# Optimization experiments

Hardware: AMD Instinct MI355X
Metric: run time of the kernel (lower is better)

Reference implementation:

```python
"""Four layers of a hybrid post-norm (DeepNorm) decoder trunk.

Per layer:
  x <- LN1(alpha*x + 0.5*SwiGLU_1(x))                 macaron half-step FFN
  x <- LN2(alpha*x + Mix(x, mem))                     parallel gated token mixers
  x <- LN3(alpha*x + 0.5*SwiGLU_2(x))                 macaron half-step FFN
Mix: one combined input projection whose columns feed
  A) DSA sparse attention: relu multi-head indexer, top-k key selection, gathered MQA attention
     with a T5 relative-position bias (bias table shared by all layers),
  B) multi-head latent attention (low-rank q / kv latents, decoupled rotary key),
  C) 4-head cross-attention into 256 memory tokens,
  plus three per-channel sigmoid gates. Each branch is projected to D_MODEL, the branches are
  merged by their gates, then one output projection.
Inputs: x (BATCH, SEQ, D_MODEL), mem (BATCH, 256, D_MODEL), positions (BATCH, SEQ) int32.
Output: (BATCH, SEQ, D_MODEL).
"""
import math
import jax, jax.numpy as jnp
from jax import lax
import numpy as np

D_MODEL = 2048
BATCH = 8
SEQ = 2048
DEPTH = 4

MEM_LEN = 256
HEAD_DIM = 128
A_HEADS = 6
IDX_HEADS = 16
IDX_DIM = 64
TOPK_MAX = 256
B_HEADS = 6
Q_LORA = 512
KV_LORA = 512
NOPE_DIM = 128
ROPE_DIM = 64
V_DIM = 128
ROPE_THETA = 10000.0
C_HEADS = 4
N_BRANCH = 3
REL_BUCKETS = 32
REL_MAX_DIST = 128
D_FF = 5632
Q_BLOCK = 128
LN_EPS = 1e-5
RMS_EPS = 1e-6
DEEPNORM_ALPHA = (2 * DEPTH) ** 0.25
DEEPNORM_BETA = (8 * DEPTH) ** -0.25
A_WIDTH = A_HEADS * HEAD_DIM
B_WIDTH = B_HEADS * V_DIM
C_WIDTH = C_HEADS * HEAD_DIM
MIX_WIDTH = A_WIDTH + B_WIDTH + C_WIDTH
IN_SIZES = (A_WIDTH, HEAD_DIM, HEAD_DIM,
            IDX_HEADS * IDX_DIM, IDX_DIM, IDX_HEADS,
            Q_LORA, KV_LORA, ROPE_DIM,
            C_WIDTH,
            N_BRANCH * D_MODEL)
IN_COLS = sum(IN_SIZES)


def layer_norm(x, g, b):
    xf = x.astype(jnp.float32)
    mu = jnp.mean(xf, axis=-1, keepdims=True)
    var = jnp.mean(jnp.square(xf - mu), axis=-1, keepdims=True)
    return ((xf - mu) * lax.rsqrt(var + LN_EPS) * g + b).astype(x.dtype)


def rms_norm(x, g):
    xf = x.astype(jnp.float32)
    return (xf * lax.rsqrt(jnp.mean(jnp.square(xf), axis=-1, keepdims=True) + RMS_EPS) * g).astype(x.dtype)


def swiglu(x, w_up, w_down):
    gate, up = jnp.split(x @ w_up, 2, axis=-1)
    return (jax.nn.silu(gate) * up) @ w_down


def rope(x, cos, sin):
    x1, x2 = jnp.split(x, 2, axis=-1)
    cos = cos.astype(x.dtype)
    sin = sin.astype(x.dtype)
    return jnp.concatenate([x1 * cos - x2 * sin, x1 * sin + x2 * cos], axis=-1)


def rel_bucket(dist):
    n = jnp.maximum(dist, 0)
    max_exact = REL_BUCKETS // 2
    nf = jnp.maximum(n, 1).astype(jnp.float32)
    large = max_exact + (jnp.log(nf / max_exact) / math.log(REL_MAX_DIST / max_exact)
                         * (REL_BUCKETS - max_exact)).astype(jnp.int32)
    large = jnp.minimum(large, REL_BUCKETS - 1)
    return jnp.where(n < max_exact, n, large)


_gather_rows = jax.vmap(lambda arr, idx: arr[idx])


def dsa_attention(qa, ka, va, iq, ik, iw, pos, rel_bias):
    B, S = qa.shape[0], qa.shape[1]
    k_sel = min(TOPK_MAX, S // 4)
    n_blk = S // Q_BLOCK
    key_idx = jnp.arange(S)
    scale = HEAD_DIM ** -0.5

    def block(i):
        t0 = i * Q_BLOCK
        q = lax.dynamic_slice_in_dim(qa, t0, Q_BLOCK, axis=1)
        qi = lax.dynamic_slice_in_dim(iq, t0, Q_BLOCK, axis=1)
        wi = lax.dynamic_slice_in_dim(iw, t0, Q_BLOCK, axis=1)
        pq = lax.dynamic_slice_in_dim(pos, t0, Q_BLOCK, axis=1)
        tq = t0 + jnp.arange(Q_BLOCK)
        dots = jnp.einsum('bthd,bsd->bths', qi, ik)
        score = jnp.einsum('bth,bths->bts', wi, jax.nn.relu(dots)).astype(jnp.float32)
        causal = key_idx[None, :] <= tq[:, None]
        score = jnp.where(causal[None], score, -jnp.inf)
        _, sel = lax.top_k(score, k_sel)
        valid = sel <= tq[None, :, None]
        k_g = _gather_rows(ka, sel)
        v_g = _gather_rows(va, sel)
        p_g = _gather_rows(pos, sel)
        logits = jnp.einsum('bthd,btkd->bhtk', q, k_g).astype(jnp.float32) * scale
        bias = rel_bias[rel_bucket(pq[:, :, None] - p_g)]
        logits = logits + jnp.moveaxis(bias, -1, 1).astype(jnp.float32)
        logits = jnp.where(valid[:, None], logits, -jnp.inf)
        p = jax.nn.softmax(logits, axis=-1).astype(v_g.dtype)
        return jnp.einsum('bhtk,btkd->bthd', p, v_g)

    out = lax.map(block, jnp.arange(n_blk))
    return jnp.transpose(out, (1, 0, 2, 3, 4)).reshape(B, S, A_HEADS * HEAD_DIM)


def causal_block_attention(q, k, v, scale):
    B, S, H = q.shape[0], q.shape[1], q.shape[2]
    n_blk = S // Q_BLOCK
    key_idx = jnp.arange(S)

    def block(i):
        t0 = i * Q_BLOCK
        qb = lax.dynamic_slice_in_dim(q, t0, Q_BLOCK, axis=1)
        tq = t0 + jnp.arange(Q_BLOCK)
        logits = jnp.einsum('bthd,bshd->bhts', qb, k).astype(jnp.float32) * scale
        logits = jnp.where((key_idx[None, :] <= tq[:, None])[None, None], logits, -jnp.inf)
        p = jax.nn.softmax(logits, axis=-1).astype(v.dtype)
        return jnp.einsum('bhts,bshd->bthd', p, v)

    out = lax.map(block, jnp.arange(n_blk))
    return jnp.transpose(out, (1, 0, 2, 3, 4)).reshape(B, S, H * v.shape[-1])


def token_mixing(h, mem, pos, cos, sin, rel_bias, w_in, q_norm, kv_norm, w_uq, w_ukv,
                 w_mem_kv, w_branch, w_out):
    B, S, D = h.shape
    splits = [int(c) for c in np.cumsum(IN_SIZES)[:-1]]
    (a_q, a_k, a_v, i_q, i_k, i_w, b_cq, b_ckv, b_kr, c_q, gates) = jnp.split(h @ w_in, splits, axis=-1)

    o_a = dsa_attention(a_q.reshape(B, S, A_HEADS, HEAD_DIM), a_k, a_v,
                        i_q.reshape(B, S, IDX_HEADS, IDX_DIM), i_k,
                        i_w * (IDX_HEADS * IDX_DIM) ** -0.5, pos, rel_bias)

    q = (rms_norm(b_cq, q_norm) @ w_uq).reshape(B, S, B_HEADS, NOPE_DIM + ROPE_DIM)
    q_nope, q_rope = jnp.split(q, [NOPE_DIM], axis=-1)
    q_rope = rope(q_rope, cos[:, :, None, :], sin[:, :, None, :])
    kv = (rms_norm(b_ckv, kv_norm) @ w_ukv).reshape(B, S, B_HEADS, NOPE_DIM + V_DIM)
    k_nope, v_b = jnp.split(kv, [NOPE_DIM], axis=-1)
    k_rope = rope(b_kr, cos, sin)
    k_rope = jnp.broadcast_to(k_rope[:, :, None, :], (B, S, B_HEADS, ROPE_DIM))
    o_b = causal_block_attention(jnp.concatenate([q_nope, q_rope], axis=-1),
                                 jnp.concatenate([k_nope, k_rope], axis=-1),
                                 v_b, (NOPE_DIM + ROPE_DIM) ** -0.5)

    mk, mv = jnp.split((mem @ w_mem_kv).reshape(B, mem.shape[1], 2, C_HEADS, HEAD_DIM), 2, axis=2)
    mk, mv = mk[:, :, 0], mv[:, :, 0]
    logits = jnp.einsum('bthd,bmhd->bhtm', c_q.reshape(B, S, C_HEADS, HEAD_DIM), mk).astype(jnp.float32)
    p = jax.nn.softmax(logits * HEAD_DIM ** -0.5, axis=-1).astype(mv.dtype)
    o_c = jnp.einsum('bhtm,bmhd->bthd', p, mv).reshape(B, S, C_WIDTH)

    y = jnp.stack([o_a @ w_branch[:A_WIDTH],
                   o_b @ w_branch[A_WIDTH:A_WIDTH + B_WIDTH],
                   o_c @ w_branch[A_WIDTH + B_WIDTH:]], axis=-2)
    g = jax.nn.sigmoid(gates.reshape(B, S, N_BRANCH, D))
    return jnp.sum(g * y, axis=-2) @ w_out


def setup_inputs(seed: int = 0) -> dict:
    key = jax.random.key(seed)
    ks = jax.random.split(key, 20)

    def nrm(k, shape, scale):
        return jax.random.normal(k, shape, jnp.float32) * scale

    offset = jax.random.randint(ks[2], (BATCH, 1), 0, 1024, dtype=jnp.int32)
    positions = offset + jnp.arange(SEQ, dtype=jnp.int32)[None, :]
    beta = DEEPNORM_BETA
    return {
        'x': nrm(ks[0], (BATCH, SEQ, D_MODEL), 1.0),
        'mem': nrm(ks[1], (BATCH, MEM_LEN, D_MODEL), 1.0),
        'positions': positions,
        'rel_bias': nrm(ks[3], (REL_BUCKETS, A_HEADS), 0.5),
        'ln_g': 1.0 + nrm(ks[4], (DEPTH, 3, D_MODEL), 0.02),
        'ln_b': nrm(ks[5], (DEPTH, 3, D_MODEL), 0.02),
        'ffn1_up': nrm(ks[6], (DEPTH, D_MODEL, 2 * D_FF), D_MODEL ** -0.5),
        'ffn1_down': nrm(ks[7], (DEPTH, D_FF, D_MODEL), beta * D_FF ** -0.5),
        'w_in': nrm(ks[8], (DEPTH, D_MODEL, IN_COLS), D_MODEL ** -0.5),
        'q_norm': 1.0 + nrm(ks[9], (DEPTH, Q_LORA), 0.02),
        'kv_norm': 1.0 + nrm(ks[10], (DEPTH, KV_LORA), 0.02),
        'w_uq': nrm(ks[11], (DEPTH, Q_LORA, B_HEADS * (NOPE_DIM + ROPE_DIM)), Q_LORA ** -0.5),
        'w_ukv': nrm(ks[12], (DEPTH, KV_LORA, B_HEADS * (NOPE_DIM + V_DIM)), KV_LORA ** -0.5),
        'w_mem_kv': nrm(ks[13], (DEPTH, D_MODEL, 2 * C_WIDTH), D_MODEL ** -0.5),
        'w_branch': nrm(ks[14], (DEPTH, MIX_WIDTH, D_MODEL), beta * HEAD_DIM ** -0.5 * 0.5),
        'w_out': nrm(ks[15], (DEPTH, D_MODEL, D_MODEL), beta * D_MODEL ** -0.5),
        'ffn2_up': nrm(ks[16], (DEPTH, D_MODEL, 2 * D_FF), D_MODEL ** -0.5),
        'ffn2_down': nrm(ks[17], (DEPTH, D_FF, D_MODEL), beta * D_FF ** -0.5),
    }


def reference(x, mem, positions, rel_bias, ln_g, ln_b, ffn1_up, ffn1_down, w_in, q_norm, kv_norm,
              w_uq, w_ukv, w_mem_kv, w_branch, w_out, ffn2_up, ffn2_down):
    inv_freq = ROPE_THETA ** (-jnp.arange(0, ROPE_DIM, 2, dtype=jnp.float32) / ROPE_DIM)
    ang = positions.astype(jnp.float32)[..., None] * inv_freq
    cos, sin = jnp.cos(ang), jnp.sin(ang)
    for l in range(DEPTH):
        x = layer_norm(DEEPNORM_ALPHA * x + 0.5 * swiglu(x, ffn1_up[l], ffn1_down[l]), ln_g[l, 0], ln_b[l, 0])
        mix = token_mixing(x, mem, positions, cos, sin, rel_bias, w_in[l], q_norm[l], kv_norm[l],
                           w_uq[l], w_ukv[l], w_mem_kv[l], w_branch[l], w_out[l])
        x = layer_norm(DEEPNORM_ALPHA * x + mix, ln_g[l, 1], ln_b[l, 1])
        x = layer_norm(DEEPNORM_ALPHA * x + 0.5 * swiglu(x, ffn2_up[l], ffn2_down[l]), ln_g[l, 2], ln_b[l, 2])
    return x
```

## Files before the change

### kernel.hip

```cpp
#include <hip/hip_runtime.h>
#include <cstdio>
#include <cstdint>

#ifndef REP_UP
#define REP_UP 1
#endif
#ifndef REP_GA
#define REP_GA 1
#endif
#ifndef REP_PRO
#define REP_PRO 1
#endif
#ifndef REP_LN
#define REP_LN 1
#endif
#ifndef REP_BA
#define REP_BA 1
#endif
#ifndef REP_IDX
#define REP_IDX 1
#endif
#ifndef ONE_LAUNCH
#define ONE_LAUNCH 1
#endif

#define GAS __attribute__((address_space(1)))
#define LAS __attribute__((address_space(3)))
typedef _Float16 half_t;
typedef _Float16 h16x8 __attribute__((ext_vector_type(8)));
typedef _Float16 h16x4 __attribute__((ext_vector_type(4)));
typedef _Float16 h16x2 __attribute__((ext_vector_type(2)));
typedef float f32x4 __attribute__((ext_vector_type(4)));
typedef float f32x2 __attribute__((ext_vector_type(2)));
typedef unsigned u32x4 __attribute__((ext_vector_type(4)));
typedef unsigned u32x2 __attribute__((ext_vector_type(2)));
typedef int i32x4 __attribute__((ext_vector_type(4)));

constexpr int D = 2048, BATCH = 8, SEQ = 2048, M = BATCH * SEQ, DEPTH = 4, MEML = 256, HD = 128;
constexpr int A_HEADS = 6, IDX_HEADS = 16, IDX_DIM = 64, TOPK = 256, B_HEADS = 6, QL = 512, KVL = 512, NOPE = 128, ROPE = 64, VD = 128, C_HEADS = 4;
constexpr int DFF = 5632, IN_COLS = 9872, PROJ_LD = 9984;
constexpr int QB_LD = 1280, KVB_LD = 1536, LATN_LD = 1024;
constexpr float LN_EPS = 1e-5f, RMS_EPS = 1e-6f;
constexpr float ALPHA = 1.681792830507429f;
constexpr int PC_AQ = 0, PC_AK = 768, PC_AV = 896, PC_IQ = 1024, PC_IK = 2048, PC_KR = 2112, PC_IW = 2176, PC_CQL = 2304, PC_CKVL = 2816, PC_CQ = 3328, PC_GATES = 3840;
constexpr int NWAVES = 8, NTHREADS = 512;

constexpr size_t al256(size_t x) { return (x + 255) & ~(size_t)255; }
constexpr size_t WS_CTL = 0, CTL_ZERO_BYTES = 1u << 20;
constexpr size_t SZ_WUP = (size_t)2 * DFF * D * 2, SZ_WDN = (size_t)D * DFF * 2, SZ_WIN = (size_t)PROJ_LD * D * 2, SZ_WUQ = (size_t)QB_LD * QL * 2, SZ_WUKV = (size_t)KVB_LD * KVL * 2;
constexpr size_t SZ_WBR = (size_t)D * D * 2, SZ_WOUT = (size_t)D * D * 2;
constexpr size_t LW_UP1 = 0, LW_DN1 = LW_UP1 + SZ_WUP, LW_IN = LW_DN1 + SZ_WDN, LW_UQ = LW_IN + SZ_WIN, LW_UKV = LW_UQ + SZ_WUQ, LW_BR = LW_UKV + SZ_WUKV, LW_OUT = LW_BR + SZ_WBR,
                 LW_UP2 = LW_OUT + SZ_WOUT, LW_DN2 = LW_UP2 + SZ_WUP, LW_END = LW_DN2 + SZ_WDN;
constexpr size_t WS_W = CTL_ZERO_BYTES;
constexpr size_t WS_WMEM = WS_W + (size_t)DEPTH * LW_END;
constexpr size_t WS_X16 = WS_WMEM + (size_t)DEPTH * 1024 * D * 2;
constexpr size_t WS_R1 = WS_X16 + (size_t)M * D * 2;
constexpr size_t R1_PRELN = (size_t)M * DFF * 2;
constexpr size_t WS_OCAT = WS_R1 + (size_t)M * PROJ_LD * 2;
constexpr size_t WS_QB = WS_OCAT + (size_t)M * D * 2;
constexpr size_t WS_KVB = WS_QB + (size_t)M * QB_LD * 2;
constexpr size_t WS_LATN = WS_KVB + (size_t)M * KVB_LD * 2;
constexpr size_t WS_KROPE = WS_LATN + (size_t)M * LATN_LD * 2;
constexpr size_t WS_TMP = WS_KROPE + (size_t)M * ROPE * 2;
constexpr size_t WS_SEL = WS_TMP + (size_t)M * D * 4;
constexpr size_t WS_CS = WS_SEL + (size_t)M * TOPK * 2;
constexpr size_t WS_MEM16 = WS_CS + (size_t)M * 64 * 4;
constexpr size_t WS_MEMKV = WS_MEM16 + (size_t)BATCH * MEML * D * 2;
constexpr size_t WS_LUT = WS_MEMKV + (size_t)BATCH * MEML * 4096 * 2;
constexpr size_t WS_SELM = WS_LUT + 1024;
constexpr size_t WS_END = WS_SELM + (size_t)M * 32 * 8;
static_assert(R1_PRELN + (size_t)M * D * 4 <= (size_t)M * PROJ_LD * 2, "preLN fits behind h16");
static_assert(WS_W % 256 == 0 && LW_END % 256 == 0, "align");

constexpr int CW_BAR = 4096;

constexpr int RING_BYTES = 131072, LDSCTL_OFF = RING_BYTES, LDS_BYTES = 147456;

#define LDS_WAIT() asm volatile("s_waitcnt lgkmcnt(0)" ::: "memory")
#define VM_WAIT() asm volatile("s_waitcnt vmcnt(0)" ::: "memory")
__device__ __forceinline__ unsigned pkh(float lo, float hi) { h16x2 v; v.x = (half_t)lo; v.y = (half_t)hi; return __builtin_bit_cast(unsigned, v); }
__device__ __forceinline__ float wave_sum(float v) {
#pragma unroll
    for (int o = 1; o < 64; o <<= 1) v += __shfl_xor(v, o);
    return v;
}
__device__ __forceinline__ float wave_max(float v) {
#pragma unroll
    for (int o = 1; o < 64; o <<= 1) v = fmaxf(v, __shfl_xor(v, o));
    return v;
}
__device__ __forceinline__ float xshfl_f(float v, int mask, int lane) { return __builtin_bit_cast(float, __builtin_amdgcn_ds_bpermute((lane ^ mask) << 2, __builtin_bit_cast(int, v))); }
__device__ __forceinline__ int xshfl_i(int v, int mask, int lane) { return __builtin_amdgcn_ds_bpermute((lane ^ mask) << 2, v); }
__device__ __forceinline__ float fast_sigmoid(float x) { return __builtin_amdgcn_rcpf(1.0f + __builtin_amdgcn_exp2f(-1.4426950408889634f * x)); }

__device__ __forceinline__ int lane_id() { return (int)__builtin_amdgcn_mbcnt_hi(~0u, __builtin_amdgcn_mbcnt_lo(~0u, 0u)); }
#define XB_TMO      128
#define XB_XCNT(j)  (256  + 64 * (j))
#define XB_XSUB(j)  (1280 + 64 * (j))
#define XB_XGEN(j)  (2304 + 64 * (j))
#define XB_TOP      3328
#define XB_TOPGEN   3392
#define XCD_BAR_WORDS 3456
#define XB_SPIN_CAP (1u << 20)
__device__ __forceinline__ unsigned xb_ld(unsigned* p)              { return __hip_atomic_load(p, __ATOMIC_RELAXED, __HIP_MEMORY_SCOPE_AGENT); }
__device__ __forceinline__ unsigned xb_add(unsigned* p, unsigned v) { return __hip_atomic_fetch_add(p, v, __ATOMIC_RELAXED, __HIP_MEMORY_SCOPE_AGENT); }
__device__ __forceinline__ unsigned xb_xcc_id() { return (unsigned)__builtin_amdgcn_s_getreg((3 << 11) | 20) & 0xFu; }
#define XB_SPIN(cond, bar) do { unsigned _sp = 0; while (cond) { __builtin_amdgcn_s_sleep(1); \
    if ((++_sp & 255u) == 0u) { if (xb_ld(&(bar)[XB_TMO])) break; if (_sp > XB_SPIN_CAP) { atomicAdd(&(bar)[XB_TMO], 1u); break; } } } } while (0)
struct XcdBarrier { unsigned* bar; unsigned x; volatile LAS unsigned* st; int wave; };
#define xb_is_t0() (b.wave == 0 && __builtin_amdgcn_mbcnt_hi(~0u, __builtin_amdgcn_mbcnt_lo(~0u, 0u)) == 0u)
__device__ __forceinline__ XcdBarrier xcd_barrier_post(unsigned* bar, volatile LAS unsigned* st, int wave) {
    XcdBarrier b; b.bar = bar; b.x = xb_xcc_id(); b.st = st; b.wave = wave;
    if (xb_is_t0()) (void)xb_add(&bar[XB_XCNT(b.x)], 1u);
    return b;
}
__device__ __forceinline__ void xcd_barrier_complete(unsigned* bar, unsigned x, unsigned& nloc, unsigned& nx) {
    const unsigned G = gridDim.x * gridDim.y * gridDim.z;
    unsigned sum, cnt, mine, sp = 0u;
    for (;;) {
        sum = 0u; cnt = 0u; mine = 0u;
#pragma unroll
        for (unsigned j = 0; j < 16; ++j) { const unsigned c = xb_ld(&bar[XB_XCNT(j)]); sum += c; cnt += (c > 0u) ? 1u : 0u; mine = (j == x) ? c : mine; }
        if (sum == G) break;
        __builtin_amdgcn_s_sleep(1);
        if ((++sp & 255u) == 0u) { if (xb_ld(&bar[XB_TMO])) break; if (sp > XB_SPIN_CAP) { atomicAdd(&bar[XB_TMO], 1u); break; } }
    }
    nloc = mine > 0u ? mine : 1u; nx = cnt > 0u ? cnt : 1u;
}
__device__ __forceinline__ void xcd_barrier(const XcdBarrier& b) {
    asm volatile("s_waitcnt vmcnt(0)" ::: "memory");
    __syncthreads();
    if (xb_is_t0()) {
        unsigned* bar = b.bar;
        __builtin_amdgcn_s_waitcnt(0);
        const unsigned nloc = b.st[0], nx = b.st[1];
        const unsigned old = xb_add(&bar[XB_XSUB(b.x)], 1u);
        const unsigned gen = old / nloc;
        if (old + 1u == (gen + 1u) * nloc) {
            __builtin_amdgcn_fence(__ATOMIC_RELEASE, "agent");
            asm volatile("s_waitcnt vmcnt(0)" ::: "memory");
            const unsigned og = xb_add(&bar[XB_TOP], 1u);
            const unsigned tg = og / nx;
            if (og + 1u == (tg + 1u) * nx) xb_add(&bar[XB_TOPGEN], 1u);
            else XB_SPIN(xb_ld(&bar[XB_TOPGEN]) == tg, bar);
            __builtin_amdgcn_fence(__ATOMIC_ACQUIRE, "agent");
            xb_add(&bar[XB_XGEN(b.x)], 1u);
            asm volatile("s_waitcnt vmcnt(0)" ::: "memory");
        } else {
            XB_SPIN(xb_ld(&bar[XB_XGEN(b.x)]) == gen, bar);
            __builtin_amdgcn_fence(__ATOMIC_ACQUIRE, "agent");
            asm volatile("s_waitcnt vmcnt(0)" ::: "memory");
        }
    }
    __syncthreads();
}

namespace pg8 {
constexpr int BM = 256, BK = 64, HALF = 128, HTB = HALF * BK * 2, STAGE_BYTES = 8 * HTB, NXCD = 8, WGM = 8;
__host__ __device__ __forceinline__ int lds_byte(int r, int c) { const int st = (r >> 4) * 2 + (c >> 5), rr = r & 15, cc = c & 31, ob = rr * 64 + cc * 2; return st * 1024 + (ob ^ (((ob >> 9) & 1) << 5)); }
__host__ __device__ __forceinline__ void stage_rc(int b, int& R, int& C) { const int st = b / 1024, sb = b % 1024, swz = sb ^ (((sb >> 9) & 1) << 5); R = (st >> 1) * 16 + swz / 64; C = (st & 1) * 32 + (swz % 64) / 2; }
__host__ __device__ __forceinline__ int perm32(int rho) { const int n = rho >> 4, i = rho & 15; return 8 * (i >> 2) + 4 * n + (i & 3); }
struct Unit { int pm, pn; };
struct Gemm { const half_t* A; const half_t* Bt; int lda, ldb, K; };
struct StaticOrder {
    int nM, nN, nwg, G, c;
    __host__ __device__ void init(int M_, int N_, int G_, int c_) { nM = M_ / BM; nN = N_ / BM; nwg = nM * nN; G = G_; c = c_; }
    __host__ __device__ bool next(int i, Unit& u) const {
        const long L = (long)i * G + c; if (L >= nwg) return false;
        int wgid = (int)L; { const int q = nwg / NXCD, r = nwg % NXCD, xcd = wgid % NXCD, off = wgid / NXCD; wgid = (xcd < r ? xcd * (q + 1) : r * (q + 1) + (xcd - r) * q) + off; }
        const int nig = WGM * nN, gid = wgid / nig, fm = gid * WGM, gsz = (nM - fm) < WGM ? (nM - fm) : WGM;
        u.pm = fm + ((wgid % nig) % gsz); u.pn = (wgid % nig) / gsz; return true;
    }
};
template <class Epi>
__device__ __forceinline__ void gemm_phase(LAS unsigned char* lds, const Gemm g, const StaticOrder& S0, const Epi& E, int wave_) {
    StaticOrder S = S0; asm volatile("" : "+s"(S.c));
    int w_ = wave_; asm volatile("" : "+s"(w_)); int tid_ = w_ * 64 + lane_id(); asm volatile("" : "+v"(tid_));
    const int tid = tid_, wid = __builtin_amdgcn_readfirstlane(tid >> 6), lane = tid & 63, wr = wid >> 2, wc = wid & 3, fr = lane & 15, fq = lane >> 4;
    const int K = g.K, nt = K / BK;
    unsigned voffA[2], voffB[2];
#pragma unroll
    for (int i = 0; i < 2; ++i) { int R, C; stage_rc(tid * 16 + i * 8192, R, C); const int Rb = Epi::PERM ? ((R & ~31) + perm32(R & 31)) : R;
        voffA[i] = (unsigned)(R * g.lda + C) * 2u; voffB[i] = (unsigned)(Rb * g.ldb + C) * 2u; }
    const size_t kstep = (size_t)(BK * 2);
    const size_t hstepA = (size_t)HALF * g.lda * 2, hstepB = (size_t)HALF * g.ldb * 2;
    const size_t tstepA = 2 * hstepA, tstepB = 2 * hstepB;
    const unsigned ldsw = (unsigned)wid * 1024u;
    const int aoff = lds_byte(wr * 64 + fr, fq * 8), boff = lds_byte(wc * 32 + fr, fq * 8);
#define PG8_SA(b, h) (((b) * 2 + (h)) * HTB)
#define PG8_SB(b, h) ((4 + (b) * 2 + (h)) * HTB)
#define PG8_STAGE(bufoff, gbase, voff) do { _Pragma("unroll") for (int _i = 0; _i < 2; ++_i) \
        __builtin_amdgcn_global_load_lds((const unsigned*)((const char*)(gbase) + (voff)[_i]), (LAS unsigned*)(lds + (bufoff) + ldsw + _i * 8192), 16, 0, 0); } while (0)
#define PG8_LDA(dst, b, h) do { _Pragma("unroll") for (int m = 0; m < 4; ++m) _Pragma("unroll") for (int k = 0; k < 2; ++k) dst[m][k] = *(const LAS h16x8*)(lds + PG8_SA(b, h) + aoff + m * 2048 + k * 1024); } while (0)
#define PG8_LDB(dst, b, h) do { _Pragma("unroll") for (int n = 0; n < 2; ++n) _Pragma("unroll") for (int k = 0; k < 2; ++k) dst[n][k] = *(const LAS h16x8*)(lds + PG8_SB(b, h) + boff + n * 2048 + k * 1024); } while (0)
#define PG8_MMA(ai, bj, At, Bt) do { __builtin_amdgcn_s_setprio(1); _Pragma("unroll") for (int m = 0; m < 4; ++m) _Pragma("unroll") for (int n = 0; n < 2; ++n) _Pragma("unroll") for (int k = 0; k < 2; ++k) \
        acc[ai][bj][m][n] = __builtin_amdgcn_mfma_f32_16x16x32_f16(Bt[n][k], At[m][k], acc[ai][bj][m][n], 0, 0, 0); __builtin_amdgcn_s_setprio(0); } while (0)
#define PG8_WAIT_V(n) asm volatile("s_waitcnt vmcnt(" #n ")" ::: "memory")
#define PG8_WAIT_L(n) asm volatile("s_waitcnt lgkmcnt(" #n ")" ::: "memory")
#define PG8_BAR __builtin_amdgcn_s_barrier()
#define PG8_SCHED __builtin_amdgcn_sched_barrier(0)
    Unit cur, nxt; int ui = 0;
    if (!S.next(0, cur)) return;
    f32x4 acc[2][2][4][2];
#pragma unroll
    for (int a = 0; a < 2; ++a)
#pragma unroll
        for (int b = 0; b < 2; ++b)
#pragma unroll
            for (int m = 0; m < 4; ++m)
#pragma unroll
                for (int n = 0; n < 2; ++n) acc[a][b][m][n] = (f32x4){0.f, 0.f, 0.f, 0.f};
    h16x8 At[4][2], B0[2][2], B1[2][2];
    const char* cA = (const char*)g.A + (size_t)cur.pm * tstepA; const char* cB = (const char*)g.Bt + (size_t)cur.pn * tstepB;
    PG8_STAGE(PG8_SB(0, 0), cB, voffB); PG8_STAGE(PG8_SB(0, 1), cB + hstepB, voffB); PG8_STAGE(PG8_SA(0, 0), cA, voffA); PG8_STAGE(PG8_SA(0, 1), cA + hstepA, voffA);
    if (wr == 1) PG8_BAR;
    PG8_WAIT_V(2); PG8_BAR;
    PG8_STAGE(PG8_SB(1, 0), cB + kstep, voffB); PG8_STAGE(PG8_SA(1, 0), cA + kstep, voffA); PG8_STAGE(PG8_SB(1, 1), cB + hstepB + kstep, voffB);
    PG8_WAIT_V(6); PG8_BAR;
    for (;;) {
        const bool has_next = S.next(ui + 1, nxt);
        const char* nA = has_next ? (const char*)g.A + (size_t)nxt.pm * tstepA : cA; const char* nB = has_next ? (const char*)g.Bt + (size_t)nxt.pn * tstepB : cB;
        for (int t = 0; t < nt; t += 2) {
            const bool last = (t == nt - 2);
            const char* a1 = cA + (size_t)(t + 1) * kstep;
            const char* a2 = last ? nA : cA + (size_t)(t + 2) * kstep; const char* b2 = last ? nB : cB + (size_t)(t + 2) * kstep;
            const char* a3 = a2 + kstep; const char* b3 = b2 + kstep;
            E.mid(acc, cur, t, wr, wc, fr, fq);
            PG8_LDB(B0, 0, 0); PG8_LDB(B1, 0, 1); PG8_SCHED; PG8_LDA(At, 0, 0); PG8_STAGE(PG8_SA(1, 1), a1 + hstepA, voffA);
            PG8_WAIT_V(8); PG8_WAIT_L(0); PG8_BAR; PG8_MMA(0, 0, At, B0); PG8_MMA(0, 1, At, B1); PG8_BAR; PG8_SCHED;
            PG8_LDA(At, 0, 1); PG8_STAGE(PG8_SB(0, 0), b2, voffB); PG8_STAGE(PG8_SB(0, 1), b2 + hstepB, voffB); PG8_STAGE(PG8_SA(0, 0), a2, voffA);
            PG8_WAIT_V(8); PG8_WAIT_L(0); PG8_BAR; PG8_MMA(1, 0, At, B0); PG8_MMA(1, 1, At, B1); PG8_BAR; PG8_SCHED;
            PG8_LDB(B0, 1, 0); PG8_LDB(B1, 1, 1); PG8_SCHED; PG8_LDA(At, 1, 0); PG8_STAGE(PG8_SA(0, 1), a2 + hstepA, voffA);
            PG8_WAIT_V(8); PG8_WAIT_L(0); PG8_BAR; PG8_MMA(0, 0, At, B0); PG8_MMA(0, 1, At, B1); PG8_BAR; PG8_SCHED;
            PG8_LDA(At, 1, 1); PG8_STAGE(PG8_SB(1, 0), b3, voffB); PG8_STAGE(PG8_SB(1, 1), b3 + hstepB, voffB); PG8_STAGE(PG8_SA(1, 0), a3, voffA);
            PG8_WAIT_V(8); PG8_WAIT_L(0); PG8_BAR; PG8_MMA(1, 0, At, B0); PG8_MMA(1, 1, At, B1); PG8_BAR; PG8_SCHED;
        }
        if (wr == 0) PG8_BAR;
        E(acc, cur, wr, wc, fr, fq);
        if (!has_next) break;
#pragma unroll
        for (int a = 0; a < 2; ++a)
#pragma unroll
            for (int b = 0; b < 2; ++b)
#pragma unroll
                for (int m = 0; m < 4; ++m)
#pragma unroll
                    for (int n = 0; n < 2; ++n) acc[a][b][m][n] = (f32x4){0.f, 0.f, 0.f, 0.f};
        cur = nxt; cA = nA; cB = nB; ++ui;
        if (wr == 1) PG8_BAR;
    }
    PG8_WAIT_V(0);
    PG8_BAR;
#undef PG8_SA
#undef PG8_SB
#undef PG8_STAGE
#undef PG8_LDA
#undef PG8_LDB
#undef PG8_MMA
#undef PG8_WAIT_V
#undef PG8_WAIT_L
#undef PG8_BAR
#undef PG8_SCHED
}

typedef f32x4 Acc[2][2][4][2];
struct EpiBase { __device__ __forceinline__ void mid(Acc&, const Unit&, int, int, int, int, int) const {} };
struct EpiSwiglu : EpiBase {
    static constexpr bool PERM = true;
    half_t* H; int ldh;
    __device__ __forceinline__ void operator()(const Acc& acc, const Unit& u, int wr, int wc, int fr, int fq) const {
        const int row0 = u.pm * BM + wr * 64 + fr, col0 = u.pn * 128 + wc * 32 + 8 * fq;
#pragma unroll
        for (int ai = 0; ai < 2; ++ai)
#pragma unroll
            for (int m = 0; m < 4; ++m) {
                half_t* rowp = H + (size_t)(row0 + ai * HALF + m * 16) * ldh + col0;
                float o[8];
#pragma unroll
                for (int n = 0; n < 2; ++n)
#pragma unroll
                    for (int j = 0; j < 4; ++j) { const float gt = acc[ai][0][m][n][j], up = acc[ai][1][m][n][j]; o[n * 4 + j] = gt * fast_sigmoid(gt) * up; }
                u32x4 w; w.x = pkh(o[0], o[1]); w.y = pkh(o[2], o[3]); w.z = pkh(o[4], o[5]); w.w = pkh(o[6], o[7]);
                *(u32x4*)rowp = w;
            }
    }
};
struct EpiResid : EpiBase {
    static constexpr bool PERM = false;
    const float* X; float* O; float alpha, coef;
    __device__ __forceinline__ void operator()(const Acc& acc, const Unit& u, int wr, int wc, int fr, int fq) const {
        const int row0 = u.pm * BM + wr * 64 + fr, col0 = u.pn * BM + wc * 32 + 4 * fq;
#pragma unroll
        for (int ai = 0; ai < 2; ++ai)
#pragma unroll
            for (int m = 0; m < 4; ++m) { const size_t off = (size_t)(row0 + ai * HALF + m * 16) * D + col0;
#pragma unroll
                for (int bj = 0; bj < 2; ++bj)
#pragma unroll
                    for (int n = 0; n < 2; ++n) { const f32x4 xv = *(const f32x4*)(X + off + bj * HALF + n * 16);
                        *(f32x4*)(O + off + bj * HALF + n * 16) = xv * alpha + acc[ai][bj][m][n] * coef; }
                asm volatile("" ::: "memory"); }
    }
};
struct EpiH16 : EpiBase {
    static constexpr bool PERM = true;
    half_t* O; int ldc; int sig_from;
    __device__ __forceinline__ void operator()(const Acc& acc, const Unit& u, int wr, int wc, int fr, int fq) const {
        const int row0 = u.pm * BM + wr * 64 + fr, col0 = u.pn * BM + wc * 32 + 8 * fq;
        const bool sg = u.pn >= sig_from;
#pragma unroll
        for (int ai = 0; ai < 2; ++ai)
#pragma unroll
            for (int m = 0; m < 4; ++m) { half_t* rowp = O + (size_t)(row0 + ai * HALF + m * 16) * ldc + col0;
#pragma unroll
                for (int bj = 0; bj < 2; ++bj) { f32x4 v0 = acc[ai][bj][m][0], v1 = acc[ai][bj][m][1];
                    if (sg) {
#pragma unroll
                        for (int j = 0; j < 4; ++j) { v0[j] = fast_sigmoid(v0[j]); v1[j] = fast_sigmoid(v1[j]); } }
                    u32x4 w; w.x = pkh(v0[0], v0[1]); w.y = pkh(v0[2], v0[3]); w.z = pkh(v1[0], v1[1]); w.w = pkh(v1[2], v1[3]);
                    *(u32x4*)(rowp + bj * HALF) = w; } }
    }
};
template <int MODE> struct EpiBranch : EpiBase {
    static constexpr bool PERM = false;
    const half_t* G; int ldg; float* T; half_t* O;
    __device__ __forceinline__ void operator()(const Acc& acc, const Unit& u, int wr, int wc, int fr, int fq) const {
        const int row0 = u.pm * BM + wr * 64 + fr, col0 = u.pn * BM + wc * 32 + 4 * fq;
#pragma unroll
        for (int ai = 0; ai < 2; ++ai)
#pragma unroll
            for (int m = 0; m < 4; ++m) { const int row = row0 + ai * HALF + m * 16; const size_t off = (size_t)row * D + col0;
#pragma unroll
                for (int bj = 0; bj < 2; ++bj)
#pragma unroll
                    for (int n = 0; n < 2; ++n) { const int co = bj * HALF + n * 16;
                        const h16x4 gv = *(const h16x4*)(G + (size_t)row * ldg + col0 + co);
                        f32x4 v = acc[ai][bj][m][n]; v[0] *= (float)gv[0]; v[1] *= (float)gv[1]; v[2] *= (float)gv[2]; v[3] *= (float)gv[3];
                        if (MODE >= 1) v += *(const f32x4*)(T + off + co);
                        if (MODE <= 1) *(f32x4*)(T + off + co) = v;
                        else { u32x2 w; w.x = pkh(v[0], v[1]); w.y = pkh(v[2], v[3]); *(u32x2*)(O + off + co) = w; } }
                asm volatile("" ::: "memory"); }
    }
};
}

enum { PX_X16 = 0, PX_R1, PX_PRELN, PX_OCAT, PX_QB, PX_KVB, PX_LATN, PX_KROPE, PX_TMPF, PX_SEL, PX_CS, PX_MEMKV, PX_LUT, PX_SELM, PX_MEM16, PX_WMEM, PX_N };
enum { LWX_UP1 = 0, LWX_DN1, LWX_IN, LWX_UQ, LWX_UKV, LWX_BR, LWX_OUT, LWX_UP2, LWX_DN2, LWX_N };
struct Args { const void* in[18]; float* out; unsigned char* ws; unsigned char* p[PX_N]; unsigned char* lw[DEPTH][LWX_N]; int ph_lo, ph_hi; };
struct Frame {
    LAS unsigned char* lds;
    int tid, lane, wave, G, gw, NGW;
    unsigned char* ws;
};

__device__ __forceinline__ Frame make_frame(int wave) {
    extern __shared__ __attribute__((aligned(16))) unsigned char lds_raw[];
    Frame F; F.lds = (LAS unsigned char*)lds_raw; F.wave = __builtin_amdgcn_readfirstlane(wave); asm volatile("" : "+s"(F.wave)); F.lane = lane_id(); F.tid = F.wave * 64 + F.lane;
    F.G = gridDim.x; F.gw = blockIdx.x * NWAVES + F.wave; F.NGW = F.G * NWAVES; F.ws = nullptr; return F;
}
typedef const struct Args __attribute__((address_space(4))) CArgs;
__device__ __forceinline__ int map_col(int kind, int n, float& scale) {
    scale = 1.f;
    if (kind == 0) return n;
    if (kind == 1) { if (n < DFF) return 256 * (n >> 7) + (n & 127); const int q = n - DFF; return 256 * (q >> 7) + 128 + (q & 127); }
    if (n < 2112) return n;
    if (n < 2128) { scale = 1.0f / 32.0f; return n + 64; }
    if (n < 3152) return n + 176;
    if (n < 3216) return n - 1040;
    return n + 112;
}
__device__ __forceinline__ void transpose_item(const float* W, int K, int N, half_t* WT, int kind, LAS float* scr, int item, int lane) {
    const int nblk = (N + 31) / 32, kb = item / nblk, nb = item % nblk, k0 = 64 * kb, n0 = 32 * nb;
    const int nl = (n0 + (lane & 31) < N) ? n0 + (lane & 31) : N - 1;
#pragma unroll 8
    for (int i = 0; i < 32; ++i) { const int kk = 2 * i + (lane >> 5); scr[kk * 33 + (lane & 31)] = W[(size_t)(k0 + kk) * N + nl]; }
    LDS_WAIT(); asm volatile("" ::: "memory");
    const int c = lane & 7;
#pragma unroll
    for (int j = 0; j < 4; ++j) { const int nn = (lane >> 3) + 8 * j; const int n = n0 + nn;
        if (n < N) { float sc; const int dr = map_col(kind, n, sc); const LAS float* s = scr + (8 * c) * 33 + nn;
            u32x4 o; o.x = pkh(s[0 * 33] * sc, s[1 * 33] * sc); o.y = pkh(s[2 * 33] * sc, s[3 * 33] * sc); o.z = pkh(s[4 * 33] * sc, s[5 * 33] * sc); o.w = pkh(s[6 * 33] * sc, s[7 * 33] * sc);
            *(u32x4*)(WT + (size_t)dr * K + k0 + 8 * c) = o; } }
    LDS_WAIT(); asm volatile("" ::: "memory");
}
__device__ __forceinline__ void cvt_f32_to_h16(const float* src, half_t* dst, size_t n8, size_t i0, size_t stride) {
    for (size_t i = i0; i < n8; i += stride) { const f32x4 a = *(const f32x4*)(src + i * 8), b = *(const f32x4*)(src + i * 8 + 4);
        u32x4 o; o.x = pkh(a[0], a[1]); o.y = pkh(a[2], a[3]); o.z = pkh(b[0], b[1]); o.w = pkh(b[2], b[3]); *(u32x4*)(dst + i * 8) = o; }
}

__device__ __forceinline__ void sincos_f32arg(float ang, float& c, float& s) {
    const double x = (double)ang; const double k = __builtin_rint(x * 0.15915494309189535); const double r = x - k * 6.283185307179586; const double r2 = r * r;
    double ts = r, sn = r, tc = 1.0, cn = 1.0;
#pragma unroll 1
    for (int i = 1; i <= 14; ++i) { ts *= -r2 / (double)((2 * i) * (2 * i + 1)); sn += ts; tc *= -r2 / (double)((2 * i - 1) * (2 * i)); cn += tc; }
    c = (float)cn; s = (float)sn;
}
#define PRO_JOB(Wp, Kv, Nv, WTp, kindv) do { const float* _W = (Wp); half_t* _WT = (WTp); const int _nitems = ((Kv) / 64) * (((Nv) + 31) / 32); \
    for (int it = F.gw; it < _nitems; it += F.NGW) transpose_item(_W, (Kv), (Nv), _WT, (kindv), scr, it, F.lane); } while (0)
__device__ __forceinline__ void phase_prologue(const Frame& F0, const Args __attribute__((address_space(4)))* argsp) {
    Frame F = F0; asm volatile("" : "+v"(F.lane)); asm volatile("" : "+s"(F.gw));
#define args (*argsp)
    LAS float* scr = (LAS float*)(F.lds + F.wave * 16384);
    unsigned char* ws = F.ws;
#pragma unroll 1
    for (int l = 0; l < DEPTH; ++l) {
        unsigned char* lw = ws + WS_W + (size_t)l * LW_END;
        PRO_JOB((const float*)args.in[6] + (size_t)l * D * 2 * DFF, D, 2 * DFF, (half_t*)(lw + LW_UP1), 1);
        PRO_JOB((const float*)args.in[7] + (size_t)l * DFF * D, DFF, D, (half_t*)(lw + LW_DN1), 0);
        PRO_JOB((const float*)args.in[8] + (size_t)l * D * IN_COLS, D, IN_COLS, (half_t*)(lw + LW_IN), 2);
        PRO_JOB((const float*)args.in[11] + (size_t)l * QL * 1152, QL, 1152, (half_t*)(lw + LW_UQ), 0);
        PRO_JOB((const float*)args.in[12] + (size_t)l * KVL * 1536, KVL, 1536, (half_t*)(lw + LW_UKV), 0);
        PRO_JOB((const float*)args.in[14] + (size_t)l * D * D, D, D, (half_t*)(lw + LW_BR), 0);
        PRO_JOB((const float*)args.in[15] + (size_t)l * D * D, D, D, (half_t*)(lw + LW_OUT), 0);
        PRO_JOB((const float*)args.in[16] + (size_t)l * D * 2 * DFF, D, 2 * DFF, (half_t*)(lw + LW_UP2), 1);
        PRO_JOB((const float*)args.in[17] + (size_t)l * DFF * D, DFF, D, (half_t*)(lw + LW_DN2), 0);
        PRO_JOB((const float*)args.in[13] + (size_t)l * D * 1024, D, 1024, (half_t*)(ws + WS_WMEM) + (size_t)l * 1024 * D, 0);
        { u32x4 z = {0u, 0u, 0u, 0u}; const size_t gt = (size_t)F.gw * 64 + F.lane, gs = (size_t)F.NGW * 64;
          u32x4* p1 = (u32x4*)((half_t*)(lw + LW_IN) + (size_t)2192 * D); for (size_t i = gt; i < (size_t)112 * D / 8; i += gs) p1[i] = z;
          u32x4* p2 = (u32x4*)((half_t*)(lw + LW_UQ) + (size_t)1152 * QL); for (size_t i = gt; i < (size_t)128 * QL / 8; i += gs) p2[i] = z; }
    }
    const size_t gt = (size_t)F.gw * 64 + F.lane, gs = (size_t)F.NGW * 64;
    cvt_f32_to_h16((const float*)args.in[0], (half_t*)(ws + WS_X16), (size_t)M * D / 8, gt, gs);
    cvt_f32_to_h16((const float*)args.in[1], (half_t*)(ws + WS_MEM16), (size_t)BATCH * MEML * D / 8, gt, gs);
    { const int* pos = (const int*)args.in[2]; float* cs = (float*)(ws + WS_CS);
      for (size_t i = gt; i < (size_t)M * 32; i += gs) { const int m = (int)(i >> 5), f = (int)(i & 31);
          double v = 1.0; for (int q = 0; q < f; ++q) v *= 0.7498942093324559;
          const float inv_freq = (float)v; const float ang = (float)pos[m] * inv_freq; float c, s; sincos_f32arg(ang, c, s);
          cs[(size_t)m * 64 + f] = c; cs[(size_t)m * 64 + 32 + f] = s; } }
    if (F.gw == 0) { int* lut = (int*)(ws + WS_LUT);
#undef args
        for (int n = F.lane; n <= 128; n += 64) { int bkt; if (n < 16) bkt = n; else { const float lg2 = __builtin_amdgcn_logf((float)n * (1.0f / 16.0f)); int lg = 16 + (int)(lg2 * (16.0f / 3.0f)); bkt = lg < 31 ? lg : 31; } lut[n] = bkt; } }
}

__device__ __forceinline__ void phase_ln(const Frame& F0, const float* pre, const float* g, const float* b, float* xout, half_t* x16) {
    Frame F = F0; asm volatile("" : "+v"(F.lane)); asm volatile("" : "+s"(F.gw));
    for (int m = F.gw; m < M; m += F.NGW) {
        const f32x4* xr = (const f32x4*)(pre + (size_t)m * D) + F.lane;
        f32x4 v[8]; float s = 0.f;
#pragma unroll
        for (int j = 0; j < 8; ++j) { v[j] = xr[64 * j]; s += (v[j][0] + v[j][1]) + (v[j][2] + v[j][3]); }
        const float mean = wave_sum(s) * (1.f / D); float s2 = 0.f;
#pragma unroll
        for (int j = 0; j < 8; ++j) { v[j] = v[j] - mean; s2 += (v[j][0] * v[j][0] + v[j][1] * v[j][1]) + (v[j][2] * v[j][2] + v[j][3] * v[j][3]); }
        const float rstd = 1.0f / sqrtf(wave_sum(s2) * (1.f / D) + LN_EPS);
#pragma unroll
        for (int j = 0; j < 8; ++j) { const int c = 4 * (F.lane + 64 * j); const f32x4 gg = *(const f32x4*)(g + c), bb = *(const f32x4*)(b + c);
            const f32x4 o = v[j] * rstd * gg + bb;
            *(f32x4*)(xout + (size_t)m * D + c) = o;
            u32x2 w; w.x = pkh(o[0], o[1]); w.y = pkh(o[2], o[3]); *(u32x2*)(x16 + (size_t)m * D + c) = w; }
    }
}

__device__ __forceinline__ unsigned sortable(float f) { f = f + 0.0f; unsigned u = __builtin_bit_cast(unsigned, f); return (u & 0x80000000u) ? ~u : (u | 0x80000000u); }
__device__ __forceinline__ void phase_p5(const Frame& F0, const half_t* proj, const float* qn, const float* kvn, half_t* latn, half_t* krope, const float* cs, unsigned short* sel) {
    Frame F = F0; asm volatile("" : "+v"(F.lane)); asm volatile("" : "+s"(F.gw));
    for (int m = F.gw; m < M; m += F.NGW) {
        const half_t* pr = proj + (size_t)m * PROJ_LD;
#pragma unroll
        for (int w = 0; w < 2; ++w) {
            const h16x8 v = *(const h16x8*)(pr + (w ? PC_CKVL : PC_CQL) + 8 * F.lane);
            float f[8], s = 0.f;
#pragma unroll
            for (int j = 0; j < 8; ++j) { f[j] = (float)v[j]; s += f[j] * f[j]; }
            const float r = 1.0f / sqrtf(wave_sum(s) * (1.f / 512.f) + RMS_EPS);
            const float* gp = (w ? kvn : qn) + 8 * F.lane;
            u32x4 o; o.x = pkh(f[0] * r * gp[0], f[1] * r * gp[1]); o.y = pkh(f[2] * r * gp[2], f[3] * r * gp[3]); o.z = pkh(f[4] * r * gp[4], f[5] * r * gp[5]); o.w = pkh(f[6] * r * gp[6], f[7] * r * gp[7]);
            *(u32x4*)(latn + (size_t)m * LATN_LD + w * 512 + 8 * F.lane) = o;
        }
        if (F.lane < 32) { const float x1 = (float)pr[PC_KR + F.lane], x2 = (float)pr[PC_KR + 32 + F.lane]; const float c = cs[(size_t)m * 64 + F.lane], s = cs[(size_t)m * 64 + 32 + F.lane];
            krope[(size_t)m * ROPE + F.lane] = (half_t)(x1 * c - x2 * s); krope[(size_t)m * ROPE + 32 + F.lane] = (half_t)(x1 * s + x2 * c); }
    }
}
__device__ __forceinline__ void phase_indexer(const Frame& F0, const half_t* proj, unsigned short* sel, unsigned long long* selm) {
    Frame F = F0; asm volatile("" : "+v"(F.lane)); asm volatile("" : "+v"(F.tid)); asm volatile("" : "+s"(F.wave));
    const int lane = F.lane, tid = F.tid, wave = F.wave, g4 = lane >> 4, l15 = lane & 15, hi = lane >> 5, mid = (lane >> 4) & 1;
    LAS unsigned char* lds = F.lds;
    constexpr int CHB = 256 * 128;
    const int srow = tid >> 1, spc = (tid & 1) * 4;
    int bid = blockIdx.x; asm volatile("" : "+s"(bid));
#pragma unroll 1
    for (int gi = bid; gi < BATCH * 256; gi += F.G) {
        const int b = gi >> 8, rr = gi & 255, tg = (b & 1) ? 255 - rr : rr;
        const int t0 = 8 * tg, t = t0 + wave, m = b * SEQ + t, nk = t + 1;
        unsigned short* so = sel + (size_t)m * TOPK; unsigned long long* sm = selm + (size_t)m * 32;
        if (t0 < TOPK) {
            for (int j = lane; j < TOPK; j += 64) so[j] = (unsigned short)(j < nk ? j : 0);
            if (lane < 32) { const int lo_ = 64 * lane; sm[lane] = (nk >= lo_ + 64) ? ~0ull : (nk > lo_ ? ((1ull << (nk - lo_)) - 1ull) : 0ull); }
            continue;
        }
        const half_t* pr = proj + (size_t)m * PROJ_LD;
        h16x8 af[2]; float w4[4];
#pragma unroll
        for (int ks = 0; ks < 2; ++ks) af[ks] = *(const h16x8*)(pr + PC_IQ + l15 * 64 + 32 * ks + 8 * g4);
#pragma unroll
        for (int r = 0; r < 4; ++r) w4[r] = (float)pr[PC_IW + 4 * g4 + r];
        float sc[32];
#pragma unroll
        for (int j = 0; j < 32; ++j) sc[j] = 0.f;
        const int nch = (t0 + 7) / 256 + 1;
        u32x4 kreg[4];
        const half_t* kbase = proj + (size_t)(b * SEQ + srow) * PROJ_LD + PC_IK + 8 * spc;
#define IDX_ISSUE(ch) do { const half_t* kp = kbase + (size_t)(ch) * 256 * PROJ_LD; _Pragma("unroll") for (int k = 0; k < 4; ++k) kreg[k] = *(const u32x4*)(kp + 8 * k); } while (0)
#define IDX_WRITE(buf) do { _Pragma("unroll") for (int k = 0; k < 4; ++k) *(LAS u32x4*)(lds + (buf) * CHB + srow * 128 + (((spc + k) ^ ((srow >> 1) & 7)) << 4)) = kreg[k]; } while (0)
        __syncthreads();
        IDX_ISSUE(0); IDX_WRITE(0);
        __syncthreads();
#pragma unroll
        for (int g = 0; g < 8; ++g) {
            if (g < nch) {
                if (g + 1 < nch) IDX_ISSUE(g + 1);
                LAS unsigned char* cb = lds + (g & 1) * CHB;
#pragma unroll
                for (int q = 0; q < 4; ++q) {
                    float p[4];
#pragma unroll
                    for (int k4 = 0; k4 < 4; ++k4) {
                        const int row = 16 * (4 * q + k4) + l15; const int sw = (row >> 1) & 7;
                        const h16x8 b0 = *(const LAS h16x8*)(cb + row * 128 + ((g4 ^ sw) << 4)), b1 = *(const LAS h16x8*)(cb + row * 128 + (((g4 + 4) ^ sw) << 4));
                        f32x4 d = {0.f, 0.f, 0.f, 0.f};
                        d = __builtin_amdgcn_mfma_f32_16x16x32_f16(af[0], b0, d, 0, 0, 0);
                        d = __builtin_amdgcn_mfma_f32_16x16x32_f16(af[1], b1, d, 0, 0, 0);
                        p[k4] = (w4[0] * fmaxf(d[0], 0.f) + w4[1] * fmaxf(d[1], 0.f)) + (w4[2] * fmaxf(d[2], 0.f) + w4[3] * fmaxf(d[3], 0.f));
                    }
                    const float sendA = hi ? p[0] : p[2], sendB = hi ? p[1] : p[3];
                    const float keepA = (hi ? p[2] : p[0]) + xshfl_f(sendA, 32, lane), keepB = (hi ? p[3] : p[1]) + xshfl_f(sendB, 32, lane);
                    const float send = mid ? keepA : keepB;
                    sc[4 * g + q] = (mid ? keepB : keepA) + xshfl_f(send, 16, lane);
                }
                if (g + 1 < nch) IDX_WRITE((g + 1) & 1);
                __syncthreads();
            }
        }
#undef IDX_ISSUE
#undef IDX_WRITE
        unsigned u[32];
#pragma unroll
        for (int j = 0; j < 32; ++j) { const int s = 64 * j + lane; u[j] = (s < nk) ? sortable(sc[j]) : 0u; }
        unsigned prefix = 0u;
        for (int bit = 31; bit >= 0; --bit) { const unsigned cand = prefix | (1u << bit); int cnt = 0;
#pragma unroll
            for (int j = 0; j < 32; ++j) cnt += __popcll(__ballot(u[j] >= cand));
            if (cnt >= TOPK) prefix = cand; }
        int cgt = 0;
#pragma unroll
        for (int j = 0; j < 32; ++j) cgt += __popcll(__ballot(u[j] > prefix));
        int need = TOPK - cgt;
        int pos = 0;
        const unsigned long long lt_mask = (1ull << lane) - 1ull;
#pragma unroll
        for (int j = 0; j < 32; ++j) {
            const unsigned long long beq = __ballot(u[j] == prefix);
            const int rank_eq = __popcll(beq & lt_mask);
            const bool pick = (u[j] > prefix) || (u[j] == prefix && rank_eq < need);
            const unsigned long long bp = __ballot(pick);
            if (pick) so[pos + __popcll(bp & lt_mask)] = (unsigned short)(64 * j + lane);
            if (lane == 0) sm[j] = bp;
            pos += __popcll(bp);
            const int neq = __popcll(beq); need = need > neq ? need - neq : 0;
        }
        asm volatile("" ::: "memory");
    }
    __syncthreads();
}

template <int NH, bool IS_A>
__device__ __forceinline__ void phase_gattn(const Frame& F0, const half_t* proj, const half_t* memkv, const unsigned short* sel, const int* pos, const float* relb, const int* lut, half_t* ocat) {
    Frame F = F0; asm volatile("" : "+v"(F.lane)); asm volatile("" : "+s"(F.gw));
    LAS unsigned char* wl = F.lds + F.wave * 16384;
    LAS half_t* q_l = (LAS half_t*)wl;
    LAS float* p_l = (LAS float*)(wl + 2048);
    LAS unsigned* idx_l = (LAS unsigned*)(wl + 2048 + 8192);
    LAS float* rb_l = (LAS float*)(wl + 2048 + 8192 + 1024);
    const float scale = 0.08838834764831845f;
    if (IS_A) { for (int i = F.lane; i < 32 * 8; i += 64) rb_l[i] = ((i & 7) < A_HEADS) ? relb[(i >> 3) * A_HEADS + (i & 7)] : 0.f; }
    for (int m = F.gw; m < M; m += F.NGW) {
        const int b = m / SEQ, t = m % SEQ;
        const int nk = IS_A ? (t + 1 < TOPK ? t + 1 : TOPK) : MEML;
        const half_t* qp = proj + (size_t)m * PROJ_LD + (IS_A ? PC_AQ : PC_CQ);
        for (int i = F.lane; i < NH * 16; i += 64) *(LAS u32x4*)(q_l + 8 * i) = *(const u32x4*)(qp + 8 * i);
        for (int j = F.lane; j < 256; j += 64) idx_l[j] = IS_A ? (unsigned)(b * SEQ + sel[(size_t)m * TOPK + j]) : (unsigned)(b * MEML + j);
        LDS_WAIT(); asm volatile("" ::: "memory");
        const int pq = IS_A ? pos[m] : 0;
        float lg[4][NH];
#pragma unroll
        for (int i = 0; i < 4; ++i) {
            const int j = i * 64 + F.lane; const bool valid = j < nk; const unsigned row = idx_l[valid ? j : 0];
            float bias[NH];
#pragma unroll
            for (int h = 0; h < NH; ++h) bias[h] = 0.f;
            if (IS_A) { int dist = pq - pos[row]; dist = dist < 0 ? 0 : (dist > 128 ? 128 : dist); const int bk = lut[dist];
#pragma unroll
                for (int h = 0; h < NH; ++h) bias[h] = rb_l[bk * 8 + h]; }
            if (IS_A) {
                const half_t* kp = proj + (size_t)row * PROJ_LD + PC_AK;
                float d[NH];
#pragma unroll
                for (int h = 0; h < NH; ++h) d[h] = 0.f;
#pragma unroll 4
                for (int c = 0; c < 16; ++c) { const h16x8 kv = *(const h16x8*)(kp + 8 * c);
#pragma unroll
                    for (int h = 0; h < NH; ++h) { const h16x8 qv = *(const LAS h16x8*)(q_l + h * 128 + 8 * c);
#pragma unroll
                        for (int e = 0; e < 4; ++e) { h16x2 qa, ka; qa.x = qv[2 * e]; qa.y = qv[2 * e + 1]; ka.x = kv[2 * e]; ka.y = kv[2 * e + 1]; d[h] = __builtin_amdgcn_fdot2(qa, ka, d[h], false); } } }
#pragma unroll
                for (int h = 0; h < NH; ++h) lg[i][h] = valid ? d[h] * scale + bias[h] : -INFINITY;
            } else {
#pragma unroll
                for (int h = 0; h < NH; ++h) { const half_t* kp = memkv + (size_t)row * 4096 + h * 128; float d = 0.f;
#pragma unroll 4
                    for (int c = 0; c < 16; ++c) { const h16x8 kv = *(const h16x8*)(kp + 8 * c); const h16x8 qv = *(const LAS h16x8*)(q_l + h * 128 + 8 * c);
#pragma unroll
                        for (int e = 0; e < 4; ++e) { h16x2 qa, ka; qa.x = qv[2 * e]; qa.y = qv[2 * e + 1]; ka.x = kv[2 * e]; ka.y = kv[2 * e + 1]; d = __builtin_amdgcn_fdot2(qa, ka, d, false); } }
                    lg[i][h] = valid ? d * scale : -INFINITY; }
            }
        }
#pragma unroll
        for (int h = 0; h < NH; ++h) {
            float mx = fmaxf(fmaxf(lg[0][h], lg[1][h]), fmaxf(lg[2][h], lg[3][h])); mx = wave_max(mx);
            float e[4], s = 0.f;
#pragma unroll
            for (int i = 0; i < 4; ++i) { e[i] = __expf(lg[i][h] - mx); s += e[i]; }
            s = wave_sum(s); const float inv = 1.0f / s;
#pragma unroll
            for (int i = 0; i < 4; ++i) p_l[(i * 64 + F.lane) * 8 + h] = e[i] * inv;
        }
        LDS_WAIT(); asm volatile("" ::: "memory");
        float o[NH][2];
#pragma unroll
        for (int h = 0; h < NH; ++h) { o[h][0] = 0.f; o[h][1] = 0.f; }
#pragma unroll 4
        for (int j = 0; j < nk; ++j) {
            const unsigned row = __builtin_amdgcn_readfirstlane(idx_l[j]);
            const f32x4 p0 = *(const LAS f32x4*)(p_l + j * 8), p1 = *(const LAS f32x4*)(p_l + j * 8 + 4);
            const float pp[8] = {p0[0], p0[1], p0[2], p0[3], p1[0], p1[1], p1[2], p1[3]};
            if (IS_A) { const h16x2 v = *(const h16x2*)(proj + (size_t)row * PROJ_LD + PC_AV + 2 * F.lane); const float v0 = (float)v.x, v1 = (float)v.y;
#pragma unroll
                for (int h = 0; h < NH; ++h) { o[h][0] += pp[h] * v0; o[h][1] += pp[h] * v1; } }
            else {
#pragma unroll
                for (int h = 0; h < NH; ++h) { const h16x2 v = *(const h16x2*)(memkv + (size_t)row * 4096 + 512 + h * 128 + 2 * F.lane); o[h][0] += pp[h] * (float)v.x; o[h][1] += pp[h] * (float)v.y; } }
        }
        half_t* op = ocat + (size_t)m * D + (IS_A ? 0 : 1536);
#pragma unroll
        for (int h = 0; h < NH; ++h) *(unsigned*)(op + h * 128 + 2 * F.lane) = pkh(o[h][0], o[h][1]);
        asm volatile("" ::: "memory");
    }
}

__device__ __forceinline__ void phase_battn(const Frame& F0, const half_t* qb, const half_t* kvb, const half_t* krope, const float* cs, half_t* ocat) {
    Frame F = F0; asm volatile("" : "+v"(F.lane)); asm volatile("" : "+v"(F.tid)); asm volatile("" : "+s"(F.wave));
    constexpr int KROW = 200;
    LAS half_t* k_l = (LAS half_t*)F.lds;
    LAS half_t* v_l = (LAS half_t*)(F.lds + 25600);
    LAS half_t* q_l = (LAS half_t*)(F.lds + 25600 + 16384) + F.wave * 192;
    const float scale = 0.07216878364870322f;
    const int ntask = BATCH * B_HEADS * (SEQ / 8);
    for (int task = blockIdx.x; task < ntask; task += F.G) {
        const int tt = (SEQ / 8 - 1) - task / (BATCH * B_HEADS); const int bh = task % (BATCH * B_HEADS); const int b = bh / B_HEADS, h = bh % B_HEADS;
        const int t = tt * 8 + F.wave, m = b * SEQ + t;
        { const half_t* qp = qb + (size_t)m * QB_LD + h * 192;
          for (int i = F.lane; i < 128; i += 64) q_l[i] = qp[i];
          if (F.lane < 32) { const float x1 = (float)qp[128 + F.lane], x2 = (float)qp[160 + F.lane]; const float c = cs[(size_t)m * 64 + F.lane], s = cs[(size_t)m * 64 + 32 + F.lane];
              q_l[128 + F.lane] = (half_t)(x1 * c - x2 * s); q_l[160 + F.lane] = (half_t)(x1 * s + x2 * c); } }
        float mx = -INFINITY, l = 0.f, o0 = 0.f, o1 = 0.f;
        const int nchunk = (tt * 8 + 8 + 63) / 64;
        for (int c = 0; c < nchunk; ++c) {
            __syncthreads();
            for (int i = F.tid; i < 64 * 24; i += NTHREADS) { const int r = i / 24, pc = i % 24; const int row = b * SEQ + c * 64 + r;
                const u32x4 v = (pc < 16) ? *(const u32x4*)(kvb + (size_t)row * KVB_LD + h * 256 + 8 * pc) : *(const u32x4*)(krope + (size_t)row * ROPE + 8 * (pc - 16));
                *(LAS u32x4*)(k_l + r * KROW + 8 * pc) = v; }
            for (int i = F.tid; i < 64 * 16; i += NTHREADS) { const int r = i / 16, pc = i % 16; const int row = b * SEQ + c * 64 + r;
                *(LAS u32x4*)(v_l + r * 128 + 8 * pc) = *(const u32x4*)(kvb + (size_t)row * KVB_LD + h * 256 + 128 + 8 * pc); }
            __syncthreads();
            const int s = c * 64 + F.lane; const bool valid = s <= t;
            float d = 0.f;
#pragma unroll 6
            for (int pc = 0; pc < 24; ++pc) { const h16x8 kv = *(const LAS h16x8*)(k_l + F.lane * KROW + 8 * pc); const h16x8 qv = *(const LAS h16x8*)(q_l + 8 * pc);
#pragma unroll
                for (int e = 0; e < 4; ++e) { h16x2 qa, ka; qa.x = qv[2 * e]; qa.y = qv[2 * e + 1]; ka.x = kv[2 * e]; ka.y = kv[2 * e + 1]; d = __builtin_amdgcn_fdot2(qa, ka, d, false); } }
            const float lgt = valid ? d * scale : -INFINITY;
            const float mn = fmaxf(mx, wave_max(lgt));
            const float corr = __expf(mx - mn); const float p = __expf(lgt - mn);
            l = l * corr + wave_sum(p); o0 *= corr; o1 *= corr; mx = mn;
#pragma unroll 8
            for (int j = 0; j < 64; ++j) { const float pj = __shfl(p, j); const h16x2 v = *(const LAS h16x2*)(v_l + j * 128 + 2 * F.lane); o0 += pj * (float)v.x; o1 += pj * (float)v.y; }
        }
        const float inv = 1.0f / l;
        *(unsigned*)(ocat + (size_t)m * D + 768 + h * 128 + 2 * F.lane) = pkh(o0 * inv, o1 * inv);
    }
    __syncthreads();
}

typedef float f32x16 __attribute__((ext_vector_type(16)));
typedef short s16x4v __attribute__((__vector_size__(4 * sizeof(short))));
__device__ __forceinline__ h16x4 lds_tr_read(LAS unsigned char* p) { s16x4v r = __builtin_amdgcn_ds_read_tr16_b64_v4i16((LAS s16x4v*)p); return __builtin_bit_cast(h16x4, r); }
struct AttnSrc {
    const half_t* q; int q_ld, q_hs;
    const half_t* k0; int k0_ld, k0_hs;
    const half_t* k1; int k1_ld;
    const half_t* v; int v_ld, v_hs;
    half_t* o; int o_ld, o_off;
    int nheads, kv_rows;
    float scale; const float* cs;
    const unsigned long long* selm; const int* pos; const float* relb; const int* lut;
};
template <int DQK, bool CAUSAL, int MODE>
__device__ __forceinline__ void phase_attn_mfma(const Frame& F0, const AttnSrc& T) {
    Frame F = F0; asm volatile("" : "+v"(F.lane)); asm volatile("" : "+v"(F.tid)); asm volatile("" : "+s"(F.wave));
    constexpr int NKS = DQK / 16, KROWB = (DQK == 192) ? 400 : 272, VROWB = 320, KBYTES = 64 * KROWB, VBYTES = 64 * VROWB, BUF = KBYTES + VBYTES + 256;
    constexpr int KPT = DQK / 64, VPT = 2;
    constexpr int BL_OFF = 2 * BUF;
    static_assert(2 * BUF + 1024 <= RING_BYTES, "attention LDS");
    const int lane = F.lane, hh = lane >> 5, l31 = lane & 31, wave = F.wave, tid = F.tid;
    int bid = blockIdx.x; asm volatile("" : "+s"(bid));
    LAS unsigned char* lds = F.lds;
    const float c = T.scale * 1.4426950408889634f;
    const int nbh = BATCH * T.nheads, nunits = nbh * 8;
    const int sr = tid >> 3, sp0 = tid & 7;
    const int trofs = (4 * hh + ((lane & 15) >> 2)) * VROWB + (16 * ((lane >> 4) & 1) + 4 * (lane & 3)) * 2;
    const int kofs = l31 * KROWB + 16 * hh;
#pragma unroll 1
    for (int round = 0;; ++round) {
        int u;
        if (CAUSAL && F.G == 256 && nunits == 384) { if (round == 0) u = bid; else if (round == 1 && bid >= 128) u = 511 - bid; else break; }
        else { u = bid + round * F.G; if (u >= nunits) break; }
        const int qblk = CAUSAL ? 7 - u / nbh : u / nbh; const int bh = u % nbh; const int b = bh / T.nheads, h = bh % T.nheads;
        const int R0 = 256 * qblk + 32 * wave;
        const size_t mrow = (size_t)b * SEQ + R0 + l31;
        h16x8 qf[NKS];
        { const half_t* qp = T.q + mrow * T.q_ld + h * T.q_hs + 8 * hh;
#pragma unroll
          for (int ks = 0; ks < NKS; ++ks) qf[ks] = *(const h16x8*)(qp + 16 * ks); }
        if (DQK == 192) {
            const float* csr = T.cs + mrow * 64;
#pragma unroll
            for (int a = 0; a < 2; ++a)
#pragma unroll
                for (int j = 0; j < 8; ++j) { const int idx = 16 * a + 8 * hh + j; const float cv = csr[idx], sv = csr[32 + idx]; const float x1 = (float)qf[8 + a][j], x2 = (float)qf[10 + a][j];
                    qf[8 + a][j] = (half_t)(x1 * cv - x2 * sv); qf[10 + a][j] = (half_t)(x1 * sv + x2 * cv); }
        }
        f32x16 o[4];
#pragma unroll
        for (int dt = 0; dt < 4; ++dt)
#pragma unroll
            for (int r = 0; r < 16; ++r) o[dt][r] = 0.f;
        float mrun = -1e30f, lsum = 0.f;
        const int ntiles = CAUSAL ? 4 * (qblk + 1) : T.kv_rows / 64;
        const int my_last = CAUSAL ? 4 * qblk + (wave >> 1) : ntiles - 1;
        const size_t kvrow0 = (size_t)b * T.kv_rows;
        u32x4 kreg[KPT], vreg[VPT], preg;
        int posq = 0, posq_min = 0; unsigned long long wnext = 0ull; const unsigned long long* selrow = nullptr;
        if (MODE == 1) { posq = T.pos[mrow]; posq_min = posq;
#pragma unroll
            for (int of = 1; of < 64; of <<= 1) { const int other = xshfl_i(posq_min, of, lane); posq_min = other < posq_min ? other : posq_min; }
            selrow = T.selm + mrow * 32; wnext = selrow[0]; }
#define ATT_ISSUE(j) do { const size_t row = kvrow0 + 64 * (j) + sr; const half_t* pk0 = T.k0 + row * T.k0_ld + h * T.k0_hs + 8 * sp0; const half_t* pk1 = (DQK == 192) ? T.k1 + row * T.k1_ld + 8 * sp0 : pk0; \
            const half_t* pv = T.v + row * T.v_ld + h * T.v_hs + 8 * sp0; \
            _Pragma("unroll") for (int k = 0; k < KPT; ++k) kreg[k] = (k < 2) ? *(const u32x4*)(pk0 + 64 * k) : *(const u32x4*)(pk1); \
            _Pragma("unroll") for (int k = 0; k < VPT; ++k) vreg[k] = *(const u32x4*)(pv + 64 * k); \
            if (MODE == 1) preg = *(const u32x4*)(T.pos + kvrow0 + 64 * (j) + 4 * (tid & 15)); } while (0)
#define ATT_WRITE(buf) do { LAS unsigned char* wb = lds + (buf) * BUF + sp0 * 16; _Pragma("unroll") for (int k = 0; k < KPT; ++k) *(LAS u32x4*)(wb + sr * KROWB + k * 128) = kreg[k]; \
        _Pragma("unroll") for (int k = 0; k < VPT; ++k) *(LAS u32x4*)(wb + KBYTES + sr * VROWB + k * 128) = vreg[k]; \
        if (MODE == 1) { if (tid < 16) *(LAS u32x4*)(lds + (buf) * BUF + KBYTES + VBYTES + tid * 16) = preg; } } while (0)
        __syncthreads();
        if (MODE == 1) { if (tid <= 128) ((LAS float*)(lds + BL_OFF))[tid] = T.relb[T.lut[tid] * A_HEADS + h] * 1.4426950408889634f; }
        ATT_ISSUE(0); ATT_WRITE(0);
        __syncthreads();
        const float bl31 = (MODE == 1) ? ((const LAS float*)(lds + BL_OFF))[128] : 0.f;
#pragma unroll 1
        for (int j = 0; j < ntiles; ++j) {
            const int buf = j & 1;
            if (j + 1 < ntiles) ATT_ISSUE(j + 1);
            if (j <= my_last) {
                LAS unsigned char* kb = lds + buf * BUF;
                unsigned long long wsel = 0ull;
                if (MODE == 1) { wsel = wnext; if (j < my_last) wnext = selrow[j + 1]; }
                f32x16 s0, s1;
#pragma unroll
                for (int r = 0; r < 16; ++r) { s0[r] = 0.f; s1[r] = 0.f; }
#pragma unroll
                for (int ks = 0; ks < NKS; ++ks) {
                    const h16x8 a0 = *(const LAS h16x8*)(kb + kofs + ks * 32), a1 = *(const LAS h16x8*)(kb + kofs + 32 * KROWB + ks * 32);
                    s0 = __builtin_amdgcn_mfma_f32_32x32x16_f16(a0, qf[ks], s0, 0, 0, 0);
                    s1 = __builtin_amdgcn_mfma_f32_32x32x16_f16(a1, qf[ks], s1, 0, 0, 0);
                }
                if (MODE == 1) {
                    const LAS int* pk = (const LAS int*)(kb + KBYTES + VBYTES);
                    int pkmax = pk[lane];
#pragma unroll
                    for (int of = 1; of < 64; of <<= 1) { const int other = xshfl_i(pkmax, of, lane); pkmax = other > pkmax ? other : pkmax; }
                    if (posq_min - pkmax >= 128) {
#pragma unroll
                        for (int r = 0; r < 16; ++r) { s0[r] = s0[r] * c + bl31; s1[r] = s1[r] * c + bl31; }
                    } else {
                        const LAS float* bl = (const LAS float*)(lds + BL_OFF);
#pragma unroll
                        for (int g = 0; g < 4; ++g) {
                            const i32x4 pa = *(const LAS i32x4*)(pk + 8 * g + 4 * hh), pb = *(const LAS i32x4*)(pk + 32 + 8 * g + 4 * hh);
                            const int pav[4] = {pa[0], pa[1], pa[2], pa[3]}, pbv[4] = {pb[0], pb[1], pb[2], pb[3]};
#pragma unroll
                            for (int e = 0; e < 4; ++e) { int d0 = posq - pav[e]; d0 = d0 < 0 ? 0 : (d0 > 128 ? 128 : d0); int d1 = posq - pbv[e]; d1 = d1 < 0 ? 0 : (d1 > 128 ? 128 : d1);
                                s0[4 * g + e] = s0[4 * g + e] * c + bl[d0]; s1[4 * g + e] = s1[4 * g + e] * c + bl[d1]; }
                        }
                    }
                    const unsigned wl = (unsigned)(wsel >> (4 * hh)), wh = (unsigned)(wsel >> (32 + 4 * hh));
#pragma unroll
                    for (int r = 0; r < 16; ++r) { const unsigned bitc = 1u << (8 * (r >> 2) + (r & 3)); if (!(wl & bitc)) s0[r] = -INFINITY; if (!(wh & bitc)) s1[r] = -INFINITY; }
                } else {
#pragma unroll
                    for (int r = 0; r < 16; ++r) { s0[r] *= c; s1[r] *= c; }
                    if (CAUSAL && j == my_last) {
                        const int qi = R0 + l31, k0i = 64 * j + 4 * hh;
#pragma unroll
                        for (int r = 0; r < 16; ++r) { const int key = k0i + 8 * (r >> 2) + (r & 3); if (key > qi) s0[r] = -INFINITY; if (key + 32 > qi) s1[r] = -INFINITY; }
                    }
                }
                float mx = fmaxf(s0[0], s1[0]);
#pragma unroll
                for (int r = 1; r < 16; ++r) mx = fmaxf(mx, fmaxf(s0[r], s1[r]));
                mx = fmaxf(mx, xshfl_f(mx, 32, lane));
                const float mnew = fmaxf(mrun, mx); const float alpha = __builtin_amdgcn_exp2f(mrun - mnew); mrun = mnew;
                float ps = 0.f;
#pragma unroll
                for (int r = 0; r < 16; ++r) { s0[r] = __builtin_amdgcn_exp2f(s0[r] - mnew); s1[r] = __builtin_amdgcn_exp2f(s1[r] - mnew); ps += s0[r] + s1[r]; }
                lsum = lsum * alpha + ps;
#pragma unroll
                for (int dt = 0; dt < 4; ++dt)
#pragma unroll
                    for (int r = 0; r < 16; ++r) o[dt][r] *= alpha;
                h16x8 pf[4];
#pragma unroll
                for (int sp = 0; sp < 4; ++sp)
#pragma unroll
                    for (int j2 = 0; j2 < 8; ++j2) pf[sp][j2] = (half_t)((sp >> 1) ? s1[8 * (sp & 1) + j2] : s0[8 * (sp & 1) + j2]);
                LAS unsigned char* vb = kb + KBYTES + trofs;
#pragma unroll
                for (int sp = 0; sp < 4; ++sp)
#pragma unroll
                    for (int dt = 0; dt < 4; ++dt) {
                        const h16x4 x = lds_tr_read(vb + sp * 16 * VROWB + dt * 64), y = lds_tr_read(vb + (sp * 16 + 8) * VROWB + dt * 64);
                        h16x8 av; av[0] = x[0]; av[1] = x[1]; av[2] = x[2]; av[3] = x[3]; av[4] = y[0]; av[5] = y[1]; av[6] = y[2]; av[7] = y[3];
                        o[dt] = __builtin_amdgcn_mfma_f32_32x32x16_f16(av, pf[sp], o[dt], 0, 0, 0);
                    }
            }
            if (j + 1 < ntiles) ATT_WRITE(buf ^ 1);
            __syncthreads();
        }
#undef ATT_ISSUE
#undef ATT_WRITE
        const float ltot = lsum + xshfl_f(lsum, 32, lane); const float inv = 1.0f / ltot;
        half_t* op = T.o + mrow * T.o_ld + T.o_off + h * 128 + 4 * hh;
#pragma unroll
        for (int dt = 0; dt < 4; ++dt)
#pragma unroll
            for (int g = 0; g < 4; ++g) { u32x2 w; w.x = pkh(o[dt][4 * g] * inv, o[dt][4 * g + 1] * inv); w.y = pkh(o[dt][4 * g + 2] * inv, o[dt][4 * g + 3] * inv);
                *(u32x2*)(op + 32 * dt + 8 * g) = w; }
    }
    __syncthreads();
}

constexpr int NP = 13, NPH = 2 + DEPTH * NP;
#define P_X16 ((half_t*)ap->p[PX_X16])
#define P_PROJ ((half_t*)ap->p[PX_R1])
#define P_H16 ((half_t*)ap->p[PX_R1])
#define P_PRELN ((float*)ap->p[PX_PRELN])
#define P_OCAT ((half_t*)ap->p[PX_OCAT])
#define P_QB ((half_t*)ap->p[PX_QB])
#define P_KVB ((half_t*)ap->p[PX_KVB])
#define P_LATN ((half_t*)ap->p[PX_LATN])
#define P_KROPE ((half_t*)ap->p[PX_KROPE])
#define P_TMPF ((float*)ap->p[PX_TMPF])
#define P_SEL ((unsigned short*)ap->p[PX_SEL])
#define P_CS ((const float*)ap->p[PX_CS])
#define P_MEMKV ((half_t*)ap->p[PX_MEMKV])
#define P_LUT ((const int*)ap->p[PX_LUT])
#define P_LWP(k) ((const half_t*)ap->lw[l][k])
#define PH_NOINLINE static __device__ __attribute__((noinline))
static __device__ __forceinline__ void ph_prologue(CArgs* ap, int wv) { Frame F = make_frame(wv); F.ws = ap->ws; for (int rep = 0; rep < REP_PRO; ++rep) phase_prologue(F, ap); }
PH_NOINLINE void ph_ln(CArgs* ap, int l, int which, int wv) {
    Frame F = make_frame(wv); unsigned char* ws = ap->ws;
    for (int rep = 0; rep < REP_LN; ++rep) phase_ln(F, P_PRELN, (const float*)ap->in[4] + (size_t)(l * 3 + which) * D, (const float*)ap->in[5] + (size_t)(l * 3 + which) * D, ap->out, P_X16);
}
PH_NOINLINE void ph_p5(CArgs* ap, int l, int wv) {
    Frame F = make_frame(wv); unsigned char* ws = ap->ws;
    phase_p5(F, P_PROJ, (const float*)ap->in[9] + (size_t)l * QL, (const float*)ap->in[10] + (size_t)l * KVL, P_LATN, P_KROPE, P_CS, P_SEL);
}
static __device__ __forceinline__ void ph_indexer(CArgs* ap, int wv) {
    Frame F = make_frame(wv); unsigned char* ws = ap->ws;
    for (int rep = 0; rep < REP_IDX; ++rep) phase_indexer(F, P_PROJ, P_SEL, (unsigned long long*)ap->p[PX_SELM]);
}
static __device__ __forceinline__ void ph_attn_a(CArgs* ap, int wv) {
    Frame F = make_frame(wv); unsigned char* ws = ap->ws;
    AttnSrc T; T.q = P_PROJ + PC_AQ; T.q_ld = PROJ_LD; T.q_hs = 128; T.k0 = P_PROJ + PC_AK; T.k0_ld = PROJ_LD; T.k0_hs = 0; T.k1 = nullptr; T.k1_ld = 0;
    T.v = P_PROJ + PC_AV; T.v_ld = PROJ_LD; T.v_hs = 0; T.o = P_OCAT; T.o_ld = D; T.o_off = 0; T.nheads = A_HEADS; T.kv_rows = SEQ; T.scale = 0.08838834764831845f; T.cs = nullptr;
    T.selm = (const unsigned long long*)ap->p[PX_SELM]; T.pos = (const int*)ap->in[2]; T.relb = (const float*)ap->in[3]; T.lut = P_LUT;
    phase_attn_mfma<128, true, 1>(F, T);
}
static __device__ __forceinline__ void ph_attn_c(CArgs* ap, int l, int wv) {
    Frame F = make_frame(wv); unsigned char* ws = ap->ws;
    AttnSrc T; T.q = P_PROJ + PC_CQ; T.q_ld = PROJ_LD; T.q_hs = 128; T.k0 = P_MEMKV + (size_t)l * 1024; T.k0_ld = 4096; T.k0_hs = 128; T.k1 = nullptr; T.k1_ld = 0;
    T.v = P_MEMKV + (size_t)l * 1024 + 512; T.v_ld = 4096; T.v_hs = 128; T.o = P_OCAT; T.o_ld = D; T.o_off = 1536; T.nheads = C_HEADS; T.kv_rows = MEML; T.scale = 0.08838834764831845f; T.cs = nullptr;
    T.selm = nullptr; T.pos = nullptr; T.relb = nullptr; T.lut = nullptr;
    phase_attn_mfma<128, false, 0>(F, T);
}
static __device__ __forceinline__ void ph_attn_b(CArgs* ap, int wv) {
    Frame F = make_frame(wv); unsigned char* ws = ap->ws;
    AttnSrc T; T.q = P_QB; T.q_ld = QB_LD; T.q_hs = 192; T.k0 = P_KVB; T.k0_ld = KVB_LD; T.k0_hs = 256; T.k1 = P_KROPE; T.k1_ld = ROPE;
    T.v = P_KVB + 128; T.v_ld = KVB_LD; T.v_hs = 256; T.o = P_OCAT; T.o_ld = D; T.o_off = 768; T.nheads = B_HEADS; T.kv_rows = SEQ; T.scale = 0.07216878364870322f; T.cs = P_CS;
    T.selm = nullptr; T.pos = nullptr; T.relb = nullptr; T.lut = nullptr;
    for (int rep = 0; rep < REP_BA; ++rep) phase_attn_mfma<192, true, 0>(F, T);
}
#define SITE_PTRS() CArgs* ap = kap; asm volatile("" : "+s"(ap)); unsigned char* ws = ap->ws; (void)ws
__global__ void __launch_bounds__(NTHREADS, 2) fwd_kernel(Args args) {
    extern __shared__ __attribute__((aligned(16))) unsigned char lds_raw[];
    CArgs* kap = (CArgs*)__builtin_amdgcn_kernarg_segment_ptr();
    LAS unsigned char* const lds = (LAS unsigned char*)lds_raw;
    const int G = gridDim.x;
    const int wv = __builtin_amdgcn_readfirstlane((int)threadIdx.x >> 6);
    int wv0_ = wv; asm volatile("" : "+s"(wv0_)); const int tid0 = wv0_ * 64 + lane_id();
    volatile LAS unsigned* ctl_l = (volatile LAS unsigned*)(lds + LDSCTL_OFF);
    for (int u = tid0; u < (LDS_BYTES - LDSCTL_OFF) / 4; u += NTHREADS) ctl_l[u] = 0u;
    __syncthreads();
    const int lo = args.ph_lo, hi = args.ph_hi;
    XcdBarrier bar; bar.bar = (unsigned*)(args.ws + WS_CTL) + CW_BAR; bar.x = 0; bar.st = ctl_l + 8; bar.wave = wv;
    if (hi - lo > 1) {
        bar = xcd_barrier_post((unsigned*)(args.ws + WS_CTL) + CW_BAR, ctl_l + 8, wv);
        if (tid0 == 0) { unsigned nloc, nx; xcd_barrier_complete(bar.bar, bar.x, nloc, nx); bar.st[0] = nloc; bar.st[1] = nx; }
        __syncthreads();
    }
#define IN(k) (lo <= (k) && (k) < hi)
#define SEAM(k) do { if (IN((k) + 1)) xcd_barrier(bar); } while (0)

    if (IN(0)) { SITE_PTRS(); ph_prologue(ap, wv); SEAM(0); }
    if (IN(1)) {
        SITE_PTRS();
        pg8::Gemm g{(const half_t*)ap->p[PX_MEM16], (const half_t*)ap->p[PX_WMEM], D, D, D}; pg8::StaticOrder S; S.init(BATCH * MEML, 4096, G, (int)blockIdx.x);
        pg8::EpiH16 E; E.O = P_MEMKV; E.ldc = 4096; E.sig_from = 1 << 30;
        pg8::gemm_phase(lds, g, S, E, wv);
        SEAM(1);
    }
#pragma unroll 1
    for (int l = 0; l < DEPTH; ++l) {
        const int p0 = 2 + l * NP;
        if (p0 + NP <= lo || p0 >= hi) continue;
        if (IN(p0 + 0)) {
            SITE_PTRS();
            pg8::Gemm g{P_X16, P_LWP(LWX_UP1), D, D, D}; pg8::StaticOrder S; S.init(M, 2 * DFF, G, (int)blockIdx.x);
            pg8::EpiSwiglu E; E.H = P_H16; E.ldh = DFF;
            for (int rep = 0; rep < REP_UP; ++rep) pg8::gemm_phase(lds, g, S, E, wv);
            SEAM(p0 + 0);
        }
        if (IN(p0 + 1)) {
            SITE_PTRS();
            pg8::Gemm g{P_H16, P_LWP(LWX_DN1), DFF, DFF, DFF}; pg8::StaticOrder S; S.init(M, D, G, (int)blockIdx.x);
            pg8::EpiResid E; E.X = (l == 0) ? (const float*)ap->in[0] : ap->out; E.O = P_PRELN; E.alpha = ALPHA; E.coef = 0.5f;
            pg8::gemm_phase(lds, g, S, E, wv); SEAM(p0 + 1);
        }
        if (IN(p0 + 2)) { ph_ln(kap, l, 0, wv); SEAM(p0 + 2); }
        if (IN(p0 + 3)) {
            SITE_PTRS();
            pg8::Gemm g{P_X16, P_LWP(LWX_IN), D, D, D}; pg8::StaticOrder S; S.init(M, PROJ_LD, G, (int)blockIdx.x);
            pg8::EpiH16 E; E.O = P_PROJ; E.ldc = PROJ_LD; E.sig_from = PC_GATES / 256;
            pg8::gemm_phase(lds, g, S, E, wv); SEAM(p0 + 3);
        }
        if (IN(p0 + 4)) { ph_p5(kap, l, wv); { SITE_PTRS(); ph_indexer(ap, wv); } SEAM(p0 + 4); }
        if (IN(p0 + 5)) {
            { SITE_PTRS(); pg8::Gemm g{P_LATN, P_LWP(LWX_UQ), LATN_LD, QL, QL}; pg8::StaticOrder S; S.init(M, QB_LD, G, (int)blockIdx.x);
              pg8::EpiH16 E; E.O = P_QB; E.ldc = QB_LD; E.sig_from = 1 << 30; pg8::gemm_phase(lds, g, S, E, wv); }
            { SITE_PTRS(); pg8::Gemm g{P_LATN + 512, P_LWP(LWX_UKV), LATN_LD, KVL, KVL}; pg8::StaticOrder S; S.init(M, KVB_LD, G, (int)blockIdx.x);
              pg8::EpiH16 E; E.O = P_KVB; E.ldc = KVB_LD; E.sig_from = 1 << 30; pg8::gemm_phase(lds, g, S, E, wv); }
            SEAM(p0 + 5);
        }
        if (IN(p0 + 6)) {
            { SITE_PTRS(); ph_attn_a(ap, wv); } { SITE_PTRS(); ph_attn_c(ap, l, wv); } { SITE_PTRS(); ph_attn_b(ap, wv); }
            SEAM(p0 + 6);
        }
        if (IN(p0 + 7)) {
            { SITE_PTRS(); pg8::Gemm g{P_OCAT, P_LWP(LWX_BR), D, D, 768}; pg8::StaticOrder S; S.init(M, D, G, (int)blockIdx.x);
              pg8::EpiBranch<0> E; E.G = P_PROJ + PC_GATES; E.ldg = PROJ_LD; E.T = P_TMPF; E.O = P_X16; pg8::gemm_phase(lds, g, S, E, wv); }
            { SITE_PTRS(); pg8::Gemm g{P_OCAT + 768, P_LWP(LWX_BR) + 768, D, D, 768}; pg8::StaticOrder S; S.init(M, D, G, (int)blockIdx.x);
              pg8::EpiBranch<1> E; E.G = P_PROJ + PC_GATES + D; E.ldg = PROJ_LD; E.T = P_TMPF; E.O = P_X16; pg8::gemm_phase(lds, g, S, E, wv); }
            { SITE_PTRS(); pg8::Gemm g{P_OCAT + 1536, P_LWP(LWX_BR) + 1536, D, D, 512}; pg8::StaticOrder S; S.init(M, D, G, (int)blockIdx.x);
              pg8::EpiBranch<2> E; E.G = P_PROJ + PC_GATES + 2 * D; E.ldg = PROJ_LD; E.T = P_TMPF; E.O = P_X16; pg8::gemm_phase(lds, g, S, E, wv); }
            SEAM(p0 + 7);
        }
        if (IN(p0 + 8)) {
            SITE_PTRS();
            pg8::Gemm g{P_X16, P_LWP(LWX_OUT), D, D, D}; pg8::StaticOrder S; S.init(M, D, G, (int)blockIdx.x);
            pg8::EpiResid E; E.X = ap->out; E.O = P_PRELN; E.alpha = ALPHA; E.coef = 1.0f;
            pg8::gemm_phase(lds, g, S, E, wv); SEAM(p0 + 8);
        }
        if (IN(p0 + 9)) { ph_ln(kap, l, 1, wv); SEAM(p0 + 9); }
        if (IN(p0 + 10)) {
            SITE_PTRS();
            pg8::Gemm g{P_X16, P_LWP(LWX_UP2), D, D, D}; pg8::StaticOrder S; S.init(M, 2 * DFF, G, (int)blockIdx.x);
            pg8::EpiSwiglu E; E.H = P_H16; E.ldh = DFF;
            for (int rep = 0; rep < REP_UP; ++rep) pg8::gemm_phase(lds, g, S, E, wv);
            SEAM(p0 + 10);
        }
        if (IN(p0 + 11)) {
            SITE_PTRS();
            pg8::Gemm g{P_H16, P_LWP(LWX_DN2), DFF, DFF, DFF}; pg8::StaticOrder S; S.init(M, D, G, (int)blockIdx.x);
            pg8::EpiResid E; E.X = ap->out; E.O = P_PRELN; E.alpha = ALPHA; E.coef = 0.5f;
            pg8::gemm_phase(lds, g, S, E, wv); SEAM(p0 + 11);
        }
        if (IN(p0 + 12)) { ph_ln(kap, l, 2, wv); SEAM(p0 + 12); }
    }
#undef IN
#undef SEAM
}

extern "C" void kernel_launch(void* const* d_in, const int* in_sizes, int n_in, void* d_out, int out_size, void* d_ws, size_t ws_size, hipStream_t stream) {
    static int grid = 0;
    if (grid == 0) {
        if (n_in != 18 || out_size != M * D || ws_size < WS_END) { fprintf(stderr, "kernel_launch: unexpected shapes (n_in %d out %d ws %zu need %zu)\n", n_in, out_size, ws_size, (size_t)WS_END); grid = -1; return; }
        int dev = 0, cus = 0, per_cu = 0;
        if (hipGetDevice(&dev) != hipSuccess || hipDeviceGetAttribute(&cus, hipDeviceAttributeMultiprocessorCount, dev) != hipSuccess) { grid = -1; return; }
        if (hipFuncSetAttribute((const void*)fwd_kernel, hipFuncAttributeMaxDynamicSharedMemorySize, LDS_BYTES) != hipSuccess) { fprintf(stderr, "kernel_launch: hipFuncSetAttribute failed\n"); grid = -1; return; }
        if (hipOccupancyMaxActiveBlocksPerMultiprocessor(&per_cu, (const void*)fwd_kernel, NTHREADS, LDS_BYTES) != hipSuccess || per_cu < 1) { fprintf(stderr, "kernel_launch: occupancy query says %d\n", per_cu); }
        (void)hipGetLastError();
        grid = cus;
    }
    if (grid < 0) return;
    (void)hipMemsetAsync((char*)d_ws + WS_CTL, 0, CTL_ZERO_BYTES, stream);
    Args a{};
    for (int i = 0; i < 18; ++i) a.in[i] = d_in[i];
    a.out = (float*)d_out; a.ws = (unsigned char*)d_ws;
    { unsigned char* w = (unsigned char*)d_ws;
      a.p[PX_X16] = w + WS_X16; a.p[PX_R1] = w + WS_R1; a.p[PX_PRELN] = w + WS_R1 + R1_PRELN; a.p[PX_OCAT] = w + WS_OCAT; a.p[PX_QB] = w + WS_QB; a.p[PX_KVB] = w + WS_KVB; a.p[PX_LATN] = w + WS_LATN;
      a.p[PX_KROPE] = w + WS_KROPE; a.p[PX_TMPF] = w + WS_TMP; a.p[PX_SEL] = w + WS_SEL; a.p[PX_CS] = w + WS_CS; a.p[PX_MEMKV] = w + WS_MEMKV; a.p[PX_LUT] = w + WS_LUT; a.p[PX_SELM] = w + WS_SELM;
      a.p[PX_MEM16] = w + WS_MEM16; a.p[PX_WMEM] = w + WS_WMEM;
      const size_t lwo[LWX_N] = {LW_UP1, LW_DN1, LW_IN, LW_UQ, LW_UKV, LW_BR, LW_OUT, LW_UP2, LW_DN2};
      for (int l = 0; l < DEPTH; ++l) for (int k = 0; k < LWX_N; ++k) a.lw[l][k] = w + WS_W + (size_t)l * LW_END + lwo[k]; }
#if ONE_LAUNCH
    a.ph_lo = 0; a.ph_hi = NPH;
    hipLaunchKernelGGL(fwd_kernel, dim3(grid), dim3(NTHREADS), LDS_BYTES, stream, a);
#else
    for (int p = 0; p < NPH; ++p) { a.ph_lo = p; a.ph_hi = p + 1; hipLaunchKernelGGL(fwd_kernel, dim3(grid), dim3(NTHREADS), LDS_BYTES, stream, a); }
#endif
}
```

Measured before the change: 15.37 ms.

## Keep residual stream in fp16, pair indexer rows, early-exit topk, reverse MLA block order

The residual stream and pre-LayerNorm buffers move from fp32 to fp16. The residual epilogues read the fp16 x16 copy and write fp16, and LayerNorm writes fp32 output only on the final layer, which cuts global memory traffic on every layer. The indexer now processes two query rows per wave, sharing the key tiles from LDS across two MFMA chains. Its top-k radix search breaks out early once the count hits exactly TOPK. The MLA attention phase walks blocks in reverse to balance causal work against the preceding phase, and the gated branch sum goes to a new buffer. The trade-off is lower residual precision, since fp16 rounding happens between layers.

New measurement: 14.29 ms. 1.08x faster.

```diff
diff --git a/kernel.hip b/kernel.hip
--- a/kernel.hip
+++ b/kernel.hip
@@ -68,7 +68,8 @@
 constexpr size_t WS_MEMKV = WS_MEM16 + (size_t)BATCH * MEML * D * 2;
 constexpr size_t WS_LUT = WS_MEMKV + (size_t)BATCH * MEML * 4096 * 2;
 constexpr size_t WS_SELM = WS_LUT + 1024;
-constexpr size_t WS_END = WS_SELM + (size_t)M * 32 * 8;
+constexpr size_t WS_GSUM = WS_SELM + (size_t)M * 32 * 8;
+constexpr size_t WS_END = WS_GSUM + (size_t)M * D * 2;
 static_assert(R1_PRELN + (size_t)M * D * 4 <= (size_t)M * PROJ_LD * 2, "preLN fits behind h16");
 static_assert(WS_W % 256 == 0 && LW_END % 256 == 0, "align");
 
@@ -285,21 +286,25 @@
             }
     }
 };
-struct EpiResid : EpiBase {
-    static constexpr bool PERM = false;
-    const float* X; float* O; float alpha, coef;
+struct EpiResid16 : EpiBase {
+    static constexpr bool PERM = true;
+    const half_t* X; half_t* O; float alpha, coef;
     __device__ __forceinline__ void operator()(const Acc& acc, const Unit& u, int wr, int wc, int fr, int fq) const {
-        const int row0 = u.pm * BM + wr * 64 + fr, col0 = u.pn * BM + wc * 32 + 4 * fq;
-#pragma unroll
-        for (int ai = 0; ai < 2; ++ai)
-#pragma unroll
-            for (int m = 0; m < 4; ++m) { const size_t off = (size_t)(row0 + ai * HALF + m * 16) * D + col0;
-#pragma unroll
-                for (int bj = 0; bj < 2; ++bj)
-#pragma unroll
-                    for (int n = 0; n < 2; ++n) { const f32x4 xv = *(const f32x4*)(X + off + bj * HALF + n * 16);
-                        *(f32x4*)(O + off + bj * HALF + n * 16) = xv * alpha + acc[ai][bj][m][n] * coef; }
-                asm volatile("" ::: "memory"); }
+        const int row0 = u.pm * BM + wr * 64 + fr, col0 = u.pn * BM + wc * 32 + 8 * fq;
+        h16x8 xv[2][2];
+#pragma unroll
+        for (int bj = 0; bj < 2; ++bj) xv[0][bj] = *(const h16x8*)(X + (size_t)row0 * D + col0 + bj * HALF);
+#pragma unroll
+        for (int i = 0; i < 8; ++i) { const int ai = i >> 2, m = i & 3; const size_t off = (size_t)(row0 + ai * HALF + m * 16) * D + col0;
+            if (i + 1 < 8) { const size_t offn = (size_t)(row0 + ((i + 1) >> 2) * HALF + ((i + 1) & 3) * 16) * D + col0;
+#pragma unroll
+                for (int bj = 0; bj < 2; ++bj) xv[(i + 1) & 1][bj] = *(const h16x8*)(X + offn + bj * HALF); }
+#pragma unroll
+            for (int bj = 0; bj < 2; ++bj) { const h16x8 x = xv[i & 1][bj]; const f32x4 a0 = acc[ai][bj][m][0], a1 = acc[ai][bj][m][1];
+                u32x4 w; w.x = pkh((float)x[0] * alpha + a0[0] * coef, (float)x[1] * alpha + a0[1] * coef); w.y = pkh((float)x[2] * alpha + a0[2] * coef, (float)x[3] * alpha + a0[3] * coef);
+                w.z = pkh((float)x[4] * alpha + a1[0] * coef, (float)x[5] * alpha + a1[1] * coef); w.w = pkh((float)x[6] * alpha + a1[2] * coef, (float)x[7] * alpha + a1[3] * coef);
+                *(u32x4*)(O + off + bj * HALF) = w; }
+            asm volatile("" ::: "memory"); }
     }
 };
 struct EpiH16 : EpiBase {
@@ -344,7 +349,7 @@
 };
 }
 
-enum { PX_X16 = 0, PX_R1, PX_PRELN, PX_OCAT, PX_QB, PX_KVB, PX_LATN, PX_KROPE, PX_TMPF, PX_SEL, PX_CS, PX_MEMKV, PX_LUT, PX_SELM, PX_MEM16, PX_WMEM, PX_N };
+enum { PX_X16 = 0, PX_R1, PX_PRELN, PX_OCAT, PX_QB, PX_KVB, PX_LATN, PX_KROPE, PX_TMPF, PX_SEL, PX_CS, PX_MEMKV, PX_LUT, PX_SELM, PX_MEM16, PX_WMEM, PX_GSUM, PX_N };
 enum { LWX_UP1 = 0, LWX_DN1, LWX_IN, LWX_UQ, LWX_UKV, LWX_BR, LWX_OUT, LWX_UP2, LWX_DN2, LWX_N };
 struct Args { const void* in[18]; float* out; unsigned char* ws; unsigned char* p[PX_N]; unsigned char* lw[DEPTH][LWX_N]; int ph_lo, ph_hi; };
 struct Frame {
@@ -432,22 +437,30 @@
         for (int n = F.lane; n <= 128; n += 64) { int bkt; if (n < 16) bkt = n; else { const float lg2 = __builtin_amdgcn_logf((float)n * (1.0f / 16.0f)); int lg = 16 + (int)(lg2 * (16.0f / 3.0f)); bkt = lg < 31 ? lg : 31; } lut[n] = bkt; } }
 }
 
-__device__ __forceinline__ void phase_ln(const Frame& F0, const float* pre, const float* g, const float* b, float* xout, half_t* x16) {
+__device__ __forceinline__ void phase_ln(const Frame& F0, const half_t* pre, const float* g, const float* b, half_t* x16, float* fout) {
     Frame F = F0; asm volatile("" : "+v"(F.lane)); asm volatile("" : "+s"(F.gw));
     for (int m = F.gw; m < M; m += F.NGW) {
-        const f32x4* xr = (const f32x4*)(pre + (size_t)m * D) + F.lane;
-        f32x4 v[8]; float s = 0.f;
-#pragma unroll
-        for (int j = 0; j < 8; ++j) { v[j] = xr[64 * j]; s += (v[j][0] + v[j][1]) + (v[j][2] + v[j][3]); }
+        const h16x8* xr = (const h16x8*)(pre + (size_t)m * D) + F.lane;
+        float v[4][8]; float s = 0.f;
+#pragma unroll
+        for (int j = 0; j < 4; ++j) { const h16x8 t = xr[64 * j];
+#pragma unroll
+            for (int e = 0; e < 8; ++e) { v[j][e] = (float)t[e]; s += v[j][e]; } }
         const float mean = wave_sum(s) * (1.f / D); float s2 = 0.f;
 #pragma unroll
-        for (int j = 0; j < 8; ++j) { v[j] = v[j] - mean; s2 += (v[j][0] * v[j][0] + v[j][1] * v[j][1]) + (v[j][2] * v[j][2] + v[j][3] * v[j][3]); }
+        for (int j = 0; j < 4; ++j)
+#pragma unroll
+            for (int e = 0; e < 8; ++e) { v[j][e] -= mean; s2 += v[j][e] * v[j][e]; }
         const float rstd = 1.0f / sqrtf(wave_sum(s2) * (1.f / D) + LN_EPS);
 #pragma unroll
-        for (int j = 0; j < 8; ++j) { const int c = 4 * (F.lane + 64 * j); const f32x4 gg = *(const f32x4*)(g + c), bb = *(const f32x4*)(b + c);
-            const f32x4 o = v[j] * rstd * gg + bb;
-            *(f32x4*)(xout + (size_t)m * D + c) = o;
-            u32x2 w; w.x = pkh(o[0], o[1]); w.y = pkh(o[2], o[3]); *(u32x2*)(x16 + (size_t)m * D + c) = w; }
+        for (int j = 0; j < 4; ++j) { const int c = 8 * (F.lane + 64 * j);
+            const f32x4 g0 = *(const f32x4*)(g + c), g1 = *(const f32x4*)(g + c + 4), b0 = *(const f32x4*)(b + c), b1 = *(const f32x4*)(b + c + 4);
+            f32x4 o0, o1;
+#pragma unroll
+            for (int e = 0; e < 4; ++e) { o0[e] = v[j][e] * rstd * g0[e] + b0[e]; o1[e] = v[j][4 + e] * rstd * g1[e] + b1[e]; }
+            u32x4 w; w.x = pkh(o0[0], o0[1]); w.y = pkh(o0[2], o0[3]); w.z = pkh(o1[0], o1[1]); w.w = pkh(o1[2], o1[3]);
+            *(u32x4*)(x16 + (size_t)m * D + c) = w;
+            if (fout) { *(f32x4*)(fout + (size_t)m * D + c) = o0; *(f32x4*)(fout + (size_t)m * D + c + 4) = o1; } }
     }
 }
 
@@ -469,6 +482,40 @@
         }
         if (F.lane < 32) { const float x1 = (float)pr[PC_KR + F.lane], x2 = (float)pr[PC_KR + 32 + F.lane]; const float c = cs[(size_t)m * 64 + F.lane], s = cs[(size_t)m * 64 + 32 + F.lane];
             krope[(size_t)m * ROPE + F.lane] = (half_t)(x1 * c - x2 * s); krope[(size_t)m * ROPE + 32 + F.lane] = (half_t)(x1 * s + x2 * c); }
+    }
+}
+__device__ __forceinline__ void topk_select(const float (&sc)[32], int nk, int lane_, unsigned short* so, unsigned long long* sm) {
+    int lane = lane_; asm volatile("" : "+v"(lane));
+    unsigned u[32];
+#pragma unroll
+    for (int j = 0; j < 32; ++j) { const int s = 64 * j + lane; u[j] = (s < nk) ? sortable(sc[j]) : 0u; }
+    const int nblk = (nk + 511) >> 9;
+    unsigned prefix = 0u;
+#pragma unroll 1
+    for (int bit = 31; bit >= 0; --bit) { const unsigned cand = prefix | (1u << bit); int cnt = 0;
+#pragma unroll
+        for (int bq = 0; bq < 4; ++bq) if (bq < nblk) {
+#pragma unroll
+            for (int j = 8 * bq; j < 8 * bq + 8; ++j) cnt += __popcll(__ballot(u[j] >= cand)); }
+        if (cnt >= TOPK) { prefix = cand; if (cnt == TOPK) break; } }
+    int cgt = 0;
+#pragma unroll
+    for (int bq = 0; bq < 4; ++bq) if (bq < nblk) {
+#pragma unroll
+        for (int j = 8 * bq; j < 8 * bq + 8; ++j) cgt += __popcll(__ballot(u[j] > prefix)); }
+    int need = TOPK - cgt;
+    int pos = 0;
+    const unsigned long long lt_mask = (1ull << lane) - 1ull;
+#pragma unroll
+    for (int j = 0; j < 32; ++j) {
+        const unsigned long long beq = __ballot(u[j] == prefix);
+        const int rank_eq = __popcll(beq & lt_mask);
+        const bool pick = (u[j] > prefix) || (u[j] == prefix && rank_eq < need);
+        const unsigned long long bp = __ballot(pick);
+        if (pick) so[pos + __popcll(bp & lt_mask)] = (unsigned short)(64 * j + lane);
+        if (lane == 0) sm[j] = bp;
+        pos += __popcll(bp);
+        const int neq = __popcll(beq); need = need > neq ? need - neq : 0;
     }
 }
 __device__ __forceinline__ void phase_indexer(const Frame& F0, const half_t* proj, unsigned short* sel, unsigned long long* selm) {
@@ -479,25 +526,28 @@
     const int srow = tid >> 1, spc = (tid & 1) * 4;
     int bid = blockIdx.x; asm volatile("" : "+s"(bid));
 #pragma unroll 1
-    for (int gi = bid; gi < BATCH * 256; gi += F.G) {
-        const int b = gi >> 8, rr = gi & 255, tg = (b & 1) ? 255 - rr : rr;
-        const int t0 = 8 * tg, t = t0 + wave, m = b * SEQ + t, nk = t + 1;
-        unsigned short* so = sel + (size_t)m * TOPK; unsigned long long* sm = selm + (size_t)m * 32;
+    for (int gi = bid; gi < BATCH * 128; gi += F.G) {
+        const int b = gi >> 7, rr = gi & 127, tg = ((gi >> 8) & 1) ? 127 - rr : rr;
+        const int t0 = 16 * tg;
         if (t0 < TOPK) {
-            for (int j = lane; j < TOPK; j += 64) so[j] = (unsigned short)(j < nk ? j : 0);
-            if (lane < 32) { const int lo_ = 64 * lane; sm[lane] = (nk >= lo_ + 64) ? ~0ull : (nk > lo_ ? ((1ull << (nk - lo_)) - 1ull) : 0ull); }
+#pragma unroll 1
+            for (int tk = 0; tk < 2; ++tk) { const int t = t0 + 8 * tk + wave, m = b * SEQ + t, nk = t + 1;
+                unsigned short* so = sel + (size_t)m * TOPK; unsigned long long* sm = selm + (size_t)m * 32;
+                for (int j = lane; j < TOPK; j += 64) so[j] = (unsigned short)(j < nk ? j : 0);
+                if (lane < 32) { const int lo_ = 64 * lane; sm[lane] = (nk >= lo_ + 64) ? ~0ull : (nk > lo_ ? ((1ull << (nk - lo_)) - 1ull) : 0ull); } }
             continue;
         }
-        const half_t* pr = proj + (size_t)m * PROJ_LD;
-        h16x8 af[2]; float w4[4];
-#pragma unroll
-        for (int ks = 0; ks < 2; ++ks) af[ks] = *(const h16x8*)(pr + PC_IQ + l15 * 64 + 32 * ks + 8 * g4);
-#pragma unroll
-        for (int r = 0; r < 4; ++r) w4[r] = (float)pr[PC_IW + 4 * g4 + r];
-        float sc[32];
-#pragma unroll
-        for (int j = 0; j < 32; ++j) sc[j] = 0.f;
-        const int nch = (t0 + 7) / 256 + 1;
+        const int tA = t0 + wave, tB = t0 + 8 + wave;
+        const half_t* prA = proj + (size_t)(b * SEQ + tA) * PROJ_LD; const half_t* prB = proj + (size_t)(b * SEQ + tB) * PROJ_LD;
+        h16x8 afA[2], afB[2]; float wA[4], wB[4];
+#pragma unroll
+        for (int ks = 0; ks < 2; ++ks) { afA[ks] = *(const h16x8*)(prA + PC_IQ + l15 * 64 + 32 * ks + 8 * g4); afB[ks] = *(const h16x8*)(prB + PC_IQ + l15 * 64 + 32 * ks + 8 * g4); }
+#pragma unroll
+        for (int r = 0; r < 4; ++r) { wA[r] = (float)prA[PC_IW + 4 * g4 + r]; wB[r] = (float)prB[PC_IW + 4 * g4 + r]; }
+        float scA[32], scB[32];
+#pragma unroll
+        for (int j = 0; j < 32; ++j) { scA[j] = 0.f; scB[j] = 0.f; }
+        const int nch = (t0 + 15) / 256 + 1;
         u32x4 kreg[4];
         const half_t* kbase = proj + (size_t)(b * SEQ + srow) * PROJ_LD + PC_IK + 8 * spc;
 #define IDX_ISSUE(ch) do { const half_t* kp = kbase + (size_t)(ch) * 256 * PROJ_LD; _Pragma("unroll") for (int k = 0; k < 4; ++k) kreg[k] = *(const u32x4*)(kp + 8 * k); } while (0)
@@ -512,20 +562,23 @@
                 LAS unsigned char* cb = lds + (g & 1) * CHB;
 #pragma unroll
                 for (int q = 0; q < 4; ++q) {
-                    float p[4];
+                    float pA[4], pB[4];
 #pragma unroll
                     for (int k4 = 0; k4 < 4; ++k4) {
                         const int row = 16 * (4 * q + k4) + l15; const int sw = (row >> 1) & 7;
                         const h16x8 b0 = *(const LAS h16x8*)(cb + row * 128 + ((g4 ^ sw) << 4)), b1 = *(const LAS h16x8*)(cb + row * 128 + (((g4 + 4) ^ sw) << 4));
-                        f32x4 d = {0.f, 0.f, 0.f, 0.f};
-                        d = __builtin_amdgcn_mfma_f32_16x16x32_f16(af[0], b0, d, 0, 0, 0);
-                        d = __builtin_amdgcn_mfma_f32_16x16x32_f16(af[1], b1, d, 0, 0, 0);
-                        p[k4] = (w4[0] * fmaxf(d[0], 0.f) + w4[1] * fmaxf(d[1], 0.f)) + (w4[2] * fmaxf(d[2], 0.f) + w4[3] * fmaxf(d[3], 0.f));
+                        f32x4 dA = {0.f, 0.f, 0.f, 0.f}, dB = {0.f, 0.f, 0.f, 0.f};
+                        dA = __builtin_amdgcn_mfma_f32_16x16x32_f16(afA[0], b0, dA, 0, 0, 0); dB = __builtin_amdgcn_mfma_f32_16x16x32_f16(afB[0], b0, dB, 0, 0, 0);
+                        dA = __builtin_amdgcn_mfma_f32_16x16x32_f16(afA[1], b1, dA, 0, 0, 0); dB = __builtin_amdgcn_mfma_f32_16x16x32_f16(afB[1], b1, dB, 0, 0, 0);
+                        pA[k4] = (wA[0] * fmaxf(dA[0], 0.f) + wA[1] * fmaxf(dA[1], 0.f)) + (wA[2] * fmaxf(dA[2], 0.f) + wA[3] * fmaxf(dA[3], 0.f));
+                        pB[k4] = (wB[0] * fmaxf(dB[0], 0.f) + wB[1] * fmaxf(dB[1], 0.f)) + (wB[2] * fmaxf(dB[2], 0.f) + wB[3] * fmaxf(dB[3], 0.f));
                     }
-                    const float sendA = hi ? p[0] : p[2], sendB = hi ? p[1] : p[3];
-                    const float keepA = (hi ? p[2] : p[0]) + xshfl_f(sendA, 32, lane), keepB = (hi ? p[3] : p[1]) + xshfl_f(sendB, 32, lane);
-                    const float send = mid ? keepA : keepB;
-                    sc[4 * g + q] = (mid ? keepB : keepA) + xshfl_f(send, 16, lane);
+                    { const float sendA = hi ? pA[0] : pA[2], sendB = hi ? pA[1] : pA[3];
+                      const float keepA = (hi ? pA[2] : pA[0]) + xshfl_f(sendA, 32, lane), keepB = (hi ? pA[3] : pA[1]) + xshfl_f(sendB, 32, lane);
+                      const float send = mid ? keepA : keepB; scA[4 * g + q] = (mid ? keepB : keepA) + xshfl_f(send, 16, lane); }
+                    { const float sendA = hi ? pB[0] : pB[2], sendB = hi ? pB[1] : pB[3];
+                      const float keepA = (hi ? pB[2] : pB[0]) + xshfl_f(sendA, 32, lane), keepB = (hi ? pB[3] : pB[1]) + xshfl_f(sendB, 32, lane);
+                      const float send = mid ? keepA : keepB; scB[4 * g + q] = (mid ? keepB : keepA) + xshfl_f(send, 16, lane); }
                 }
                 if (g + 1 < nch) IDX_WRITE((g + 1) & 1);
                 __syncthreads();
@@ -533,31 +586,10 @@
         }
 #undef IDX_ISSUE
 #undef IDX_WRITE
-        unsigned u[32];
-#pragma unroll
-        for (int j = 0; j < 32; ++j) { const int s = 64 * j + lane; u[j] = (s < nk) ? sortable(sc[j]) : 0u; }
-        unsigned prefix = 0u;
-        for (int bit = 31; bit >= 0; --bit) { const unsigned cand = prefix | (1u << bit); int cnt = 0;
-#pragma unroll
-            for (int j = 0; j < 32; ++j) cnt += __popcll(__ballot(u[j] >= cand));
-            if (cnt >= TOPK) prefix = cand; }
-        int cgt = 0;
-#pragma unroll
-        for (int j = 0; j < 32; ++j) cgt += __popcll(__ballot(u[j] > prefix));
-        int need = TOPK - cgt;
-        int pos = 0;
-        const unsigned long long lt_mask = (1ull << lane) - 1ull;
-#pragma unroll
-        for (int j = 0; j < 32; ++j) {
-            const unsigned long long beq = __ballot(u[j] == prefix);
-            const int rank_eq = __popcll(beq & lt_mask);
-            const bool pick = (u[j] > prefix) || (u[j] == prefix && rank_eq < need);
-            const unsigned long long bp = __ballot(pick);
-            if (pick) so[pos + __popcll(bp & lt_mask)] = (unsigned short)(64 * j + lane);
-            if (lane == 0) sm[j] = bp;
-            pos += __popcll(bp);
-            const int neq = __popcll(beq); need = need > neq ? need - neq : 0;
-        }
+        { int mA = b * SEQ + tA; asm volatile("" : "+s"(mA));
+          topk_select(scA, tA + 1, lane, sel + (size_t)mA * TOPK, selm + (size_t)mA * 32); }
+        { int mB = b * SEQ + tB; asm volatile("" : "+s"(mB));
+          topk_select(scB, tB + 1, lane, sel + (size_t)mB * TOPK, selm + (size_t)mB * 32); }
         asm volatile("" ::: "memory");
     }
     __syncthreads();
@@ -703,6 +735,7 @@
     int nheads, kv_rows;
     float scale; const float* cs;
     const unsigned long long* selm; const int* pos; const float* relb; const int* lut;
+    int rev;
 };
 template <int DQK, bool CAUSAL, int MODE>
 __device__ __forceinline__ void phase_attn_mfma(const Frame& F0, const AttnSrc& T) {
@@ -712,7 +745,7 @@
     constexpr int BL_OFF = 2 * BUF;
     static_assert(2 * BUF + 1024 <= RING_BYTES, "attention LDS");
     const int lane = F.lane, hh = lane >> 5, l31 = lane & 31, wave = F.wave, tid = F.tid;
-    int bid = blockIdx.x; asm volatile("" : "+s"(bid));
+    int bid = T.rev ? (int)(gridDim.x - 1 - blockIdx.x) : (int)blockIdx.x; asm volatile("" : "+s"(bid));
     LAS unsigned char* lds = F.lds;
     const float c = T.scale * 1.4426950408889634f;
     const int nbh = BATCH * T.nheads, nunits = nbh * 8;
@@ -863,7 +896,8 @@
 #define P_X16 ((half_t*)ap->p[PX_X16])
 #define P_PROJ ((half_t*)ap->p[PX_R1])
 #define P_H16 ((half_t*)ap->p[PX_R1])
-#define P_PRELN ((float*)ap->p[PX_PRELN])
+#define P_PRE16 ((half_t*)ap->p[PX_PRELN])
+#define P_GSUM ((half_t*)ap->p[PX_GSUM])
 #define P_OCAT ((half_t*)ap->p[PX_OCAT])
 #define P_QB ((half_t*)ap->p[PX_QB])
 #define P_KVB ((half_t*)ap->p[PX_KVB])
@@ -879,7 +913,7 @@
 static __device__ __forceinline__ void ph_prologue(CArgs* ap, int wv) { Frame F = make_frame(wv); F.ws = ap->ws; for (int rep = 0; rep < REP_PRO; ++rep) phase_prologue(F, ap); }
 PH_NOINLINE void ph_ln(CArgs* ap, int l, int which, int wv) {
     Frame F = make_frame(wv); unsigned char* ws = ap->ws;
-    for (int rep = 0; rep < REP_LN; ++rep) phase_ln(F, P_PRELN, (const float*)ap->in[4] + (size_t)(l * 3 + which) * D, (const float*)ap->in[5] + (size_t)(l * 3 + which) * D, ap->out, P_X16);
+    for (int rep = 0; rep < REP_LN; ++rep) phase_ln(F, P_PRE16, (const float*)ap->in[4] + (size_t)(l * 3 + which) * D, (const float*)ap->in[5] + (size_t)(l * 3 + which) * D, P_X16, (l == DEPTH - 1 && which == 2) ? ap->out : nullptr);
 }
 PH_NOINLINE void ph_p5(CArgs* ap, int l, int wv) {
     Frame F = make_frame(wv); unsigned char* ws = ap->ws;
@@ -893,21 +927,21 @@
     Frame F = make_frame(wv); unsigned char* ws = ap->ws;
     AttnSrc T; T.q = P_PROJ + PC_AQ; T.q_ld = PROJ_LD; T.q_hs = 128; T.k0 = P_PROJ + PC_AK; T.k0_ld = PROJ_LD; T.k0_hs = 0; T.k1 = nullptr; T.k1_ld = 0;
     T.v = P_PROJ + PC_AV; T.v_ld = PROJ_LD; T.v_hs = 0; T.o = P_OCAT; T.o_ld = D; T.o_off = 0; T.nheads = A_HEADS; T.kv_rows = SEQ; T.scale = 0.08838834764831845f; T.cs = nullptr;
-    T.selm = (const unsigned long long*)ap->p[PX_SELM]; T.pos = (const int*)ap->in[2]; T.relb = (const float*)ap->in[3]; T.lut = P_LUT;
+    T.selm = (const unsigned long long*)ap->p[PX_SELM]; T.pos = (const int*)ap->in[2]; T.relb = (const float*)ap->in[3]; T.lut = P_LUT; T.rev = 0;
     phase_attn_mfma<128, true, 1>(F, T);
 }
 static __device__ __forceinline__ void ph_attn_c(CArgs* ap, int l, int wv) {
     Frame F = make_frame(wv); unsigned char* ws = ap->ws;
     AttnSrc T; T.q = P_PROJ + PC_CQ; T.q_ld = PROJ_LD; T.q_hs = 128; T.k0 = P_MEMKV + (size_t)l * 1024; T.k0_ld = 4096; T.k0_hs = 128; T.k1 = nullptr; T.k1_ld = 0;
     T.v = P_MEMKV + (size_t)l * 1024 + 512; T.v_ld = 4096; T.v_hs = 128; T.o = P_OCAT; T.o_ld = D; T.o_off = 1536; T.nheads = C_HEADS; T.kv_rows = MEML; T.scale = 0.08838834764831845f; T.cs = nullptr;
-    T.selm = nullptr; T.pos = nullptr; T.relb = nullptr; T.lut = nullptr;
+    T.selm = nullptr; T.pos = nullptr; T.relb = nullptr; T.lut = nullptr; T.rev = 0;
     phase_attn_mfma<128, false, 0>(F, T);
 }
 static __device__ __forceinline__ void ph_attn_b(CArgs* ap, int wv) {
     Frame F = make_frame(wv); unsigned char* ws = ap->ws;
     AttnSrc T; T.q = P_QB; T.q_ld = QB_LD; T.q_hs = 192; T.k0 = P_KVB; T.k0_ld = KVB_LD; T.k0_hs = 256; T.k1 = P_KROPE; T.k1_ld = ROPE;
     T.v = P_KVB + 128; T.v_ld = KVB_LD; T.v_hs = 256; T.o = P_OCAT; T.o_ld = D; T.o_off = 768; T.nheads = B_HEADS; T.kv_rows = SEQ; T.scale = 0.07216878364870322f; T.cs = P_CS;
-    T.selm = nullptr; T.pos = nullptr; T.relb = nullptr; T.lut = nullptr;
+    T.selm = nullptr; T.pos = nullptr; T.relb = nullptr; T.lut = nullptr; T.rev = 1;
     for (int rep = 0; rep < REP_BA; ++rep) phase_attn_mfma<192, true, 0>(F, T);
 }
 #define SITE_PTRS() CArgs* ap = kap; asm volatile("" : "+s"(ap)); unsigned char* ws = ap->ws; (void)ws
@@ -953,7 +987,7 @@
         if (IN(p0 + 1)) {
             SITE_PTRS();
             pg8::Gemm g{P_H16, P_LWP(LWX_DN1), DFF, DFF, DFF}; pg8::StaticOrder S; S.init(M, D, G, (int)blockIdx.x);
-            pg8::EpiResid E; E.X = (l == 0) ? (const float*)ap->in[0] : ap->out; E.O = P_PRELN; E.alpha = ALPHA; E.coef = 0.5f;
+            pg8::EpiResid16 E; E.X = P_X16; E.O = P_PRE16; E.alpha = ALPHA; E.coef = 0.5f;
             pg8::gemm_phase(lds, g, S, E, wv); SEAM(p0 + 1);
         }
         if (IN(p0 + 2)) { ph_ln(kap, l, 0, wv); SEAM(p0 + 2); }
@@ -977,17 +1011,17 @@
         }
         if (IN(p0 + 7)) {
             { SITE_PTRS(); pg8::Gemm g{P_OCAT, P_LWP(LWX_BR), D, D, 768}; pg8::StaticOrder S; S.init(M, D, G, (int)blockIdx.x);
-              pg8::EpiBranch<0> E; E.G = P_PROJ + PC_GATES; E.ldg = PROJ_LD; E.T = P_TMPF; E.O = P_X16; pg8::gemm_phase(lds, g, S, E, wv); }
+              pg8::EpiBranch<0> E; E.G = P_PROJ + PC_GATES; E.ldg = PROJ_LD; E.T = P_TMPF; E.O = P_GSUM; pg8::gemm_phase(lds, g, S, E, wv); }
             { SITE_PTRS(); pg8::Gemm g{P_OCAT + 768, P_LWP(LWX_BR) + 768, D, D, 768}; pg8::StaticOrder S; S.init(M, D, G, (int)blockIdx.x);
-              pg8::EpiBranch<1> E; E.G = P_PROJ + PC_GATES + D; E.ldg = PROJ_LD; E.T = P_TMPF; E.O = P_X16; pg8::gemm_phase(lds, g, S, E, wv); }
+              pg8::EpiBranch<1> E; E.G = P_PROJ + PC_GATES + D; E.ldg = PROJ_LD; E.T = P_TMPF; E.O = P_GSUM; pg8::gemm_phase(lds, g, S, E, wv); }
             { SITE_PTRS(); pg8::Gemm g{P_OCAT + 1536, P_LWP(LWX_BR) + 1536, D, D, 512}; pg8::StaticOrder S; S.init(M, D, G, (int)blockIdx.x);
-              pg8::EpiBranch<2> E; E.G = P_PROJ + PC_GATES + 2 * D; E.ldg = PROJ_LD; E.T = P_TMPF; E.O = P_X16; pg8::gemm_phase(lds, g, S, E, wv); }
+              pg8::EpiBranch<2> E; E.G = P_PROJ + PC_GATES + 2 * D; E.ldg = PROJ_LD; E.T = P_TMPF; E.O = P_GSUM; pg8::gemm_phase(lds, g, S, E, wv); }
             SEAM(p0 + 7);
         }
         if (IN(p0 + 8)) {
             SITE_PTRS();
-            pg8::Gemm g{P_X16, P_LWP(LWX_OUT), D, D, D}; pg8::StaticOrder S; S.init(M, D, G, (int)blockIdx.x);
-            pg8::EpiResid E; E.X = ap->out; E.O = P_PRELN; E.alpha = ALPHA; E.coef = 1.0f;
+            pg8::Gemm g{P_GSUM, P_LWP(LWX_OUT), D, D, D}; pg8::StaticOrder S; S.init(M, D, G, (int)blockIdx.x);
+            pg8::EpiResid16 E; E.X = P_X16; E.O = P_PRE16; E.alpha = ALPHA; E.coef = 1.0f;
             pg8::gemm_phase(lds, g, S, E, wv); SEAM(p0 + 8);
         }
         if (IN(p0 + 9)) { ph_ln(kap, l, 1, wv); SEAM(p0 + 9); }
@@ -1001,7 +1035,7 @@
         if (IN(p0 + 11)) {
             SITE_PTRS();
             pg8::Gemm g{P_H16, P_LWP(LWX_DN2), DFF, DFF, DFF}; pg8::StaticOrder S; S.init(M, D, G, (int)blockIdx.x);
-            pg8::EpiResid E; E.X = ap->out; E.O = P_PRELN; E.alpha = ALPHA; E.coef = 0.5f;
+            pg8::EpiResid16 E; E.X = P_X16; E.O = P_PRE16; E.alpha = ALPHA; E.coef = 0.5f;
             pg8::gemm_phase(lds, g, S, E, wv); SEAM(p0 + 11);
         }
         if (IN(p0 + 12)) { ph_ln(kap, l, 2, wv); SEAM(p0 + 12); }
@@ -1029,7 +1063,7 @@
     { unsigned char* w = (unsigned char*)d_ws;
       a.p[PX_X16] = w + WS_X16; a.p[PX_R1] = w + WS_R1; a.p[PX_PRELN] = w + WS_R1 + R1_PRELN; a.p[PX_OCAT] = w + WS_OCAT; a.p[PX_QB] = w + WS_QB; a.p[PX_KVB] = w + WS_KVB; a.p[PX_LATN] = w + WS_LATN;
       a.p[PX_KROPE] = w + WS_KROPE; a.p[PX_TMPF] = w + WS_TMP; a.p[PX_SEL] = w + WS_SEL; a.p[PX_CS] = w + WS_CS; a.p[PX_MEMKV] = w + WS_MEMKV; a.p[PX_LUT] = w + WS_LUT; a.p[PX_SELM] = w + WS_SELM;
-      a.p[PX_MEM16] = w + WS_MEM16; a.p[PX_WMEM] = w + WS_WMEM;
+      a.p[PX_MEM16] = w + WS_MEM16; a.p[PX_WMEM] = w + WS_WMEM; a.p[PX_GSUM] = w + WS_GSUM;
       const size_t lwo[LWX_N] = {LW_UP1, LW_DN1, LW_IN, LW_UQ, LW_UKV, LW_BR, LW_OUT, LW_UP2, LW_DN2};
       for (int l = 0; l < DEPTH; ++l) for (int k = 0; k < LWX_N; ++k) a.lw[l][k] = w + WS_W + (size_t)l * LW_END + lwo[k]; }
 #if ONE_LAUNCH
```
